# Kernel optimization log

Hardware: AMD Instinct MI355X
Metric: run time of the kernel (lower is better)

Reference implementation:

```python
"""One inference step of a hybrid diffusion / flow-matching trunk (DEPTH layers).

Each layer: adaLN modulation (shift, scale, gate for each of two sub-layers from
SiLU(cond) through a per-layer linear map), sandwich RMSNorm (pre- and post-norm,
post-norm output gated into the residual), a token-mixing sub-layer with two
parallel branches fed by ONE combined input projection:
  A) windowed grouped-query attention (+-WINDOW latent keys) with a learned
     per-head sink logit, 2-D axial rotary on latent tokens, in banded blocks;
  B) short gated convolution mixer y = B * dwconv3(C * h);
each branch projected to D_MODEL, merged by per-channel sigmoid gates computed
from the input, then one output projection; then a SwiGLU channel mixer with a
centred width-3 depthwise convolution on the gate path before the activation.

Group (i), context pass: x_prompt (BATCH, SEQ, D_MODEL), modulated by c_ctx
(D_MODEL,); context queries attend to all context keys (no position); the
convolutions see the context as its own sequence.
Group (ii), denoising step: x_sample (DEC_BATCH, DEC_SEQ, D_MODEL), modulated by
c (DEC_BATCH, D_MODEL); latent queries attend in ONE softmax to the latent keys
within +-WINDOW plus all PAST_LEN cached context keys
  cache_k, cache_v (DEC_BATCH, DEPTH, PAST_LEN, N_KV_HEADS, HEAD_DIM).

Returns (y_prompt, y_sample, new_k, new_v):
  y_prompt     (BATCH, SEQ, D_MODEL)
  y_sample     (DEC_BATCH, DEC_SEQ, D_MODEL)
  new_k, new_v (BATCH, DEPTH, SEQ, N_KV_HEADS, HEAD_DIM)  per-layer context keys / values
"""
import jax, jax.numpy as jnp
from jax import lax

D_MODEL = 4096
BATCH = 32
SEQ = 256
DEPTH = 1
DEC_BATCH = 8
DEC_SEQ = 2048
PAST_LEN = 512

GRID_W = 64
N_HEADS = 32
N_KV_HEADS = 8
HEAD_DIM = D_MODEL // N_HEADS
Q_PER_KV = N_HEADS // N_KV_HEADS
WINDOW = 128
BLOCK = 128
CONV_DIM = D_MODEL // 2
CONV_K = 3
D_FF = 256 * ((8 * D_MODEL // 3 + 255) // 256)
ROPE_THETA = 10000.0
EPS = 1e-6
N_MOD = 6
Q_W = N_HEADS * HEAD_DIM
KV_W = N_KV_HEADS * HEAD_DIM
IN_W = Q_W + 2 * KV_W + 3 * CONV_DIM + 2 * D_MODEL
NEG = -1e30


def _rmsnorm(x, g):
    xf = x.astype(jnp.float32)
    y = xf * lax.rsqrt(jnp.mean(xf * xf, axis=-1, keepdims=True) + EPS)
    return (y * g.astype(jnp.float32)).astype(x.dtype)


def _modulation(cond, w_mod, b_mod):
    m = jax.nn.silu(cond) @ w_mod + b_mod
    return m.reshape(cond.shape[:-1] + (N_MOD, D_MODEL))


def _dwconv3(x, w):
    L = x.shape[1]
    xp = jnp.pad(x, ((0, 0), (1, 1), (0, 0)))
    return xp[:, :L] * w[0] + xp[:, 1:L + 1] * w[1] + xp[:, 2:] * w[2]


def _axial_rope_tables(L):
    rows = L // GRID_W
    row = jnp.repeat(jnp.arange(rows), GRID_W).astype(jnp.float32)
    col = jnp.tile(jnp.arange(GRID_W), rows).astype(jnp.float32)
    n_freq = HEAD_DIM // 4
    inv = ROPE_THETA ** (-jnp.arange(n_freq, dtype=jnp.float32) / n_freq)
    ang = jnp.concatenate([row[:, None] * inv, col[:, None] * inv], axis=-1)
    return jnp.cos(ang), jnp.sin(ang)


def _apply_axial_rope(x, cos, sin):
    B, L, H, _ = x.shape
    nf = HEAD_DIM // 4
    xf = x.astype(jnp.float32).reshape(B, L, H, 2, 2, nf)
    x1, x2 = xf[..., 0, :], xf[..., 1, :]
    c = cos.reshape(L, 1, 2, nf)
    s = sin.reshape(L, 1, 2, nf)
    out = jnp.stack([x1 * c - x2 * s, x1 * s + x2 * c], axis=-2)
    return out.reshape(B, L, H, HEAD_DIM).astype(x.dtype)


def _sink_attend(q_blk, k, v, sink, mask=None):
    B, Q = q_blk.shape[:2]
    qg = q_blk.reshape(B, Q, N_KV_HEADS, Q_PER_KV, HEAD_DIM)
    s = jnp.einsum('bqkgd,btkd->bkgqt', qg, k, preferred_element_type=jnp.float32) * (HEAD_DIM ** -0.5)
    if mask is not None:
        s = jnp.where(mask, s, NEG)
    sk = sink.astype(jnp.float32).reshape(1, N_KV_HEADS, Q_PER_KV, 1, 1)
    m = jnp.maximum(jnp.max(s, axis=-1, keepdims=True), sk)
    p = jnp.exp(s - m)
    p = (p / (jnp.sum(p, axis=-1, keepdims=True) + jnp.exp(sk - m))).astype(v.dtype)
    o = jnp.einsum('bkgqt,btkd->bqkgd', p, v)
    return o.reshape(B, Q, Q_W)


def _context_attention(q, k, v, sink):
    B, S = q.shape[:2]
    nb = S // BLOCK
    qb = q.reshape(B, nb, BLOCK, N_HEADS, HEAD_DIM).transpose(1, 0, 2, 3, 4)
    out = lax.map(lambda qi: _sink_attend(qi, k, v, sink), qb)
    return out.transpose(1, 0, 2, 3).reshape(B, S, Q_W)


def _latent_attention(q, k, v, k_ctx, v_ctx, sink):
    B, L = q.shape[:2]
    P = k_ctx.shape[1]
    nb = L // BLOCK
    pad = ((0, 0), (BLOCK, BLOCK), (0, 0), (0, 0))
    kp = jnp.pad(k, pad)
    vp = jnp.pad(v, pad)
    ctx_mask = jnp.ones((BLOCK, P), dtype=bool)

    def block(b):
        start = b * BLOCK
        qi = lax.dynamic_slice_in_dim(q, start, BLOCK, axis=1)
        kb = lax.dynamic_slice_in_dim(kp, start, 3 * BLOCK, axis=1)
        vb = lax.dynamic_slice_in_dim(vp, start, 3 * BLOCK, axis=1)
        qpos = start + jnp.arange(BLOCK)
        kpos = start - BLOCK + jnp.arange(3 * BLOCK)
        band = ((kpos[None, :] >= 0) & (kpos[None, :] < L)
                & (jnp.abs(qpos[:, None] - kpos[None, :]) <= WINDOW))
        keys = jnp.concatenate([kb, k_ctx], axis=1)
        vals = jnp.concatenate([vb, v_ctx], axis=1)
        mask = jnp.concatenate([band, ctx_mask], axis=1)
        return _sink_attend(qi, keys, vals, sink, mask)

    out = lax.map(block, jnp.arange(nb))
    return out.transpose(1, 0, 2, 3).reshape(B, L, Q_W)


def _layer(x, mod, attend, w_in, w_sconv, w_attn_o, w_conv_o, w_mix_out,
           g_pre_mix, g_post_mix, g_pre_ffn, w_ffn_up, w_ffn_conv, w_ffn_down, g_post_ffn):
    B, L = x.shape[:2]
    shift_a, scale_a, gate_a, shift_f, scale_f, gate_f = [mod[:, i][:, None, :] for i in range(N_MOD)]

    h = _rmsnorm(x, g_pre_mix) * (1 + scale_a) + shift_a
    proj = h @ w_in
    i0 = Q_W
    i1 = i0 + KV_W
    i2 = i1 + KV_W
    i3 = i2 + CONV_DIM
    i4 = i3 + CONV_DIM
    i5 = i4 + CONV_DIM
    i6 = i5 + D_MODEL
    q = proj[..., :i0].reshape(B, L, N_HEADS, HEAD_DIM)
    k = proj[..., i0:i1].reshape(B, L, N_KV_HEADS, HEAD_DIM)
    v = proj[..., i1:i2].reshape(B, L, N_KV_HEADS, HEAD_DIM)
    cb, cc, ch = proj[..., i2:i3], proj[..., i3:i4], proj[..., i4:i5]
    g_att, g_conv = proj[..., i5:i6], proj[..., i6:]

    a = attend(q, k, v)
    sc = cb * _dwconv3(cc * ch, w_sconv)
    merged = jax.nn.sigmoid(g_att) * (a @ w_attn_o) + jax.nn.sigmoid(g_conv) * (sc @ w_conv_o)
    x = x + gate_a * _rmsnorm(merged @ w_mix_out, g_post_mix)

    h = _rmsnorm(x, g_pre_ffn) * (1 + scale_f) + shift_f
    u = h @ w_ffn_up
    gt, val = u[..., :D_FF], u[..., D_FF:]
    f = (jax.nn.silu(_dwconv3(gt, w_ffn_conv)) * val) @ w_ffn_down
    x = x + gate_f * _rmsnorm(f, g_post_ffn)
    return x, k, v


def setup_inputs(seed: int = 0) -> dict:
    key = jax.random.key(seed)
    ks = jax.random.split(key, 24)
    f32 = jnp.float32

    def nrm(k, shape, s):
        return jax.random.normal(k, shape, f32) * s

    def gain(k):
        return 1.0 + 0.05 * jax.random.normal(k, (DEPTH, D_MODEL), f32)

    return {
        'x_prompt': nrm(ks[0], (BATCH, SEQ, D_MODEL), 1.0),
        'x_sample': nrm(ks[1], (DEC_BATCH, DEC_SEQ, D_MODEL), 1.0),
        'cache_k': nrm(ks[2], (DEC_BATCH, DEPTH, PAST_LEN, N_KV_HEADS, HEAD_DIM), 1.0),
        'cache_v': nrm(ks[3], (DEC_BATCH, DEPTH, PAST_LEN, N_KV_HEADS, HEAD_DIM), 1.0),
        'c': nrm(ks[4], (DEC_BATCH, D_MODEL), 1.0),
        'c_ctx': nrm(ks[5], (D_MODEL,), 1.0),
        'w_mod': nrm(ks[6], (DEPTH, D_MODEL, N_MOD * D_MODEL), 0.5 * D_MODEL ** -0.5),
        'b_mod': nrm(ks[7], (DEPTH, N_MOD * D_MODEL), 0.01),
        'g_pre_mix': gain(ks[8]),
        'w_in': nrm(ks[9], (DEPTH, D_MODEL, IN_W), D_MODEL ** -0.5),
        'w_sconv': nrm(ks[10], (DEPTH, CONV_K, CONV_DIM), CONV_K ** -0.5),
        'attn_sink': nrm(ks[11], (DEPTH, N_HEADS), 1.0),
        'w_attn_o': nrm(ks[12], (DEPTH, Q_W, D_MODEL), Q_W ** -0.5),
        'w_conv_o': nrm(ks[13], (DEPTH, CONV_DIM, D_MODEL), CONV_DIM ** -0.5),
        'w_mix_out': nrm(ks[14], (DEPTH, D_MODEL, D_MODEL), D_MODEL ** -0.5),
        'g_post_mix': gain(ks[15]),
        'g_pre_ffn': gain(ks[16]),
        'w_ffn_up': nrm(ks[17], (DEPTH, D_MODEL, 2 * D_FF), D_MODEL ** -0.5),
        'w_ffn_conv': nrm(ks[18], (DEPTH, CONV_K, D_FF), CONV_K ** -0.5),
        'w_ffn_down': nrm(ks[19], (DEPTH, D_FF, D_MODEL), D_FF ** -0.5),
        'g_post_ffn': gain(ks[20]),
    }


def reference(x_prompt, x_sample, cache_k, cache_v, c, c_ctx, w_mod, b_mod, g_pre_mix, w_in,
              w_sconv, attn_sink, w_attn_o, w_conv_o, w_mix_out, g_post_mix, g_pre_ffn,
              w_ffn_up, w_ffn_conv, w_ffn_down, g_post_ffn):
    cos, sin = _axial_rope_tables(x_sample.shape[1])
    xp, xs = x_prompt, x_sample
    new_k, new_v = [], []
    for l in range(DEPTH):
        lw = (w_in[l], w_sconv[l], w_attn_o[l], w_conv_o[l], w_mix_out[l], g_pre_mix[l],
              g_post_mix[l], g_pre_ffn[l], w_ffn_up[l], w_ffn_conv[l], w_ffn_down[l], g_post_ffn[l])
        sink = attn_sink[l]
        mod_ctx = _modulation(c_ctx[None, :], w_mod[l], b_mod[l])
        mod_lat = _modulation(c, w_mod[l], b_mod[l])

        def ctx_attend(q, k, v, sink=sink):
            return _context_attention(q, k, v, sink)

        def lat_attend(q, k, v, sink=sink, k_ctx=cache_k[:, l], v_ctx=cache_v[:, l]):
            return _latent_attention(_apply_axial_rope(q, cos, sin), _apply_axial_rope(k, cos, sin),
                                     v, k_ctx, v_ctx, sink)

        xp, k_l, v_l = _layer(xp, mod_ctx, ctx_attend, *lw)
        xs, _, _ = _layer(xs, mod_lat, lat_attend, *lw)
        new_k.append(k_l)
        new_v.append(v_l)
    k_state = jnp.stack(new_k, axis=1)
    v_state = jnp.stack(new_v, axis=1)
    return (xp, xs, k_state, v_state)
```

## Files before the change

### kernel.hip

```cpp
#include <hip/hip_runtime.h>
#include <cstdio>
#include <cstdint>

constexpr int DM = 4096, NCTX = 8192, NLAT = 16384, MTOT = 24576;
constexpr int INW = 20480, DFF = 11008, UPW = 22016, KVW = 1024, CONVD = 2048, PAST = 512;
constexpr int C_Q = 0, C_K = 4096, C_V = 5120, C_CB = 6144, C_CC = 8192, C_CH = 10240, C_GA = 12288, C_GC = 16384;
constexpr float EPS = 1e-6f;

namespace pg8 {
#define PG8_LAS __attribute__((address_space(3)))
typedef unsigned short bf16_t;
typedef short bf16x8 __attribute__((ext_vector_type(8)));
typedef float f32x4 __attribute__((ext_vector_type(4)));
typedef unsigned u32x4 __attribute__((ext_vector_type(4)));
typedef int i32x4 __attribute__((ext_vector_type(4)));
constexpr int BM = 256, BK = 64, HALF = 128, HTB = HALF * BK * 2  , STAGE_BYTES = 8 * HTB, NXCD = 8, WGM = 8;

__host__ __device__ __forceinline__ int lds_byte(int r, int c) { const int st = (r >> 4) * 2 + (c >> 5), rr = r & 15, cc = c & 31, ob = rr * 64 + cc * 2; return st * 1024 + (ob ^ (((ob >> 9) & 1) << 5)); }
__host__ __device__ __forceinline__ void stage_rc(int b, int& R, int& C) { const int st = b / 1024, sb = b % 1024, swz = sb ^ (((sb >> 9) & 1) << 5); R = (st >> 1) * 16 + swz / 64; C = (st & 1) * 32 + (swz % 64) / 2; }
__host__ __device__ __forceinline__ int perm32(int rho) { const int n = rho >> 4, i = rho & 15; return 8 * (i >> 2) + 4 * n + (i & 3); }

struct Unit { int pm, pn, pnb; };
struct Gemm { const bf16_t* A; const bf16_t* Bt; int M, N, K, lda, kj_t, kj_bytes; };

struct StaticOrder {
    int nM, nN, nwg, G, c;
    __host__ __device__ void init(int M, int N, int G_, int c_) { nM = M / BM; nN = N / BM; nwg = nM * nN; G = G_; c = c_; }
    __host__ __device__ bool next(int i, Unit& u) const {
        const long L = (long)i * G + c; if (L >= nwg) return false;
        int wgid = (int)L; { const int q = nwg / NXCD, r = nwg % NXCD, xcd = wgid % NXCD, off = wgid / NXCD; wgid = (xcd < r ? xcd * (q + 1) : r * (q + 1) + (xcd - r) * q) + off; }
        const int nig = WGM * nN, gid = wgid / nig, fm = gid * WGM, gsz = (nM - fm) < WGM ? (nM - fm) : WGM;
        u.pm = fm + ((wgid % nig) % gsz); u.pn = (wgid % nig) / gsz; u.pnb = u.pn; return true;
    }
    __device__ __forceinline__ void a_ready(const Unit&) const {}
    __device__ __forceinline__ void done(const Unit&) const {}
};
struct GroupOrder {
    int nM, nN, nwg, G, c, split = 1 << 30, off0 = 0, off1 = 0;
    __host__ __device__ void init(int M, int N, int G_, int c_) { nM = M / BM; nN = N / BM; nwg = nM * nN; G = G_; c = c_; }
    __host__ __device__ bool next(int i, Unit& u) const {
        const long L = (long)i * G + c; if (L >= nwg) return false;
        const int w = (int)L, nig = WGM * nN, gid = w / nig, fm = gid * WGM, gsz = (nM - fm) < WGM ? (nM - fm) : WGM;
        u.pm = fm + ((w % nig) % gsz); u.pnb = (w % nig) / gsz; u.pn = u.pnb + (u.pnb < split ? off0 : off1); return true;
    }
    __device__ __forceinline__ void a_ready(const Unit&) const {}
    __device__ __forceinline__ void done(const Unit&) const {}
};

__device__ __forceinline__ unsigned cvt_pk_bf16(float lo, float hi) { unsigned r; asm volatile("v_cvt_pk_bf16_f32 %0, %1, %2" : "=v"(r) : "v"(lo), "v"(hi)); return r; }
__device__ __forceinline__ float bf_lo(unsigned w) { return __uint_as_float(w << 16); }
__device__ __forceinline__ float bf_hi(unsigned w) { return __uint_as_float(w & 0xffff0000u); }
__device__ __forceinline__ u32x4 pack8(const f32x4 v0, const f32x4 v1) { u32x4 w; w.x = cvt_pk_bf16(v0[0], v0[1]); w.y = cvt_pk_bf16(v0[2], v0[3]); w.z = cvt_pk_bf16(v1[0], v1[1]); w.w = cvt_pk_bf16(v1[2], v1[3]); return w; }

struct EpiStore {
    typedef f32x4 acc_t;
    static constexpr bool PERM = true, HAS_MID = false;
    bf16_t* O; int ldc;
    __device__ __forceinline__ void mid(f32x4 (&)[2][2][4][2], const Unit&, int, int, int, int) const {}
    __device__ __forceinline__ void operator()(const f32x4 (&acc)[2][2][4][2], const Unit& u, int wr, int wc, int fr_, int fq_) const {
        int fr = fr_, fq = fq_; asm volatile("" : "+v"(fr), "+v"(fq));
        const int row0 = u.pm * BM + wr * 64 + fr, col0 = u.pn * BM + wc * 32 + 8 * fq;
#pragma unroll
        for (int ai = 0; ai < 2; ++ai)
#pragma unroll
            for (int m = 0; m < 4; ++m) { bf16_t* rowp = O + (size_t)(row0 + ai * HALF + m * 16) * ldc + col0;
#pragma unroll
                for (int bj = 0; bj < 2; ++bj) *(u32x4*)(rowp + bj * HALF) = pack8(acc[ai][bj][m][0], acc[ai][bj][m][1]); }
    }
};

struct EpiIn {
    typedef f32x4 acc_t;
    static constexpr bool PERM = true, HAS_MID = false;
    bf16_t* P; float* newk; float* newv; const float* rcos; const float* rsin;
    __device__ __forceinline__ void mid(f32x4 (&)[2][2][4][2], const Unit&, int, int, int, int) const {}
    __device__ __forceinline__ void operator()(const f32x4 (&acc)[2][2][4][2], const Unit& u, int wr, int wc, int fr_, int fq_) const {
        int fr = fr_, fq = fq_; asm volatile("" : "+v"(fr), "+v"(fq));
        const int row0 = u.pm * BM + wr * 64 + fr, col0 = u.pn * BM + wc * 32 + 8 * fq;
        const bool rope = (u.pn < 20) && (u.pm >= 32);
        const bool kout = (u.pm < 32) && (u.pn >= 16) && (u.pn < 20);
        const bool vout = (u.pm < 32) && (u.pn >= 20) && (u.pn < 24);
#pragma unroll
        for (int ai = 0; ai < 2; ++ai)
#pragma unroll
            for (int m = 0; m < 4; ++m) {
                const int row = row0 + ai * HALF + m * 16;
                f32x4 cs = (f32x4){1.f, 1.f, 1.f, 1.f}, sn = (f32x4){0.f, 0.f, 0.f, 0.f};
                if (rope) { const int pos = (row - NCTX) & 2047; cs = *(const f32x4*)(rcos + pos * 64 + 16 * wc + 4 * fq); sn = *(const f32x4*)(rsin + pos * 64 + 16 * wc + 4 * fq); }
                bf16_t* rowp = P + (size_t)row * INW + col0;
#pragma unroll
                for (int bj = 0; bj < 2; ++bj) {
                    f32x4 v0 = acc[ai][bj][m][0], v1 = acc[ai][bj][m][1];
                    if (kout) { float* kp = newk + (size_t)row * KVW + (u.pn - 16) * 256 + bj * HALF + 64 * (wc >> 1) + 16 * (wc & 1) + 4 * fq; *(f32x4*)kp = v0; *(f32x4*)(kp + 32) = v1; }
                    if (vout) { float* vp = newv + (size_t)row * KVW + (u.pn - 20) * 256 + bj * HALF + wc * 32 + 8 * fq; *(f32x4*)vp = v0; *(f32x4*)(vp + 4) = v1; }
                    if (rope) { const f32x4 o0 = v0 * cs - v1 * sn, o1 = v0 * sn + v1 * cs; v0 = o0; v1 = o1; }
                    __builtin_nontemporal_store(pack8(v0, v1), (u32x4*)(rowp + bj * HALF));
                }
            }
    }
};


struct EpiIn8 {
    typedef i32x4 acc_t;
    static constexpr bool PERM = true, HAS_MID = false;
    bf16_t* P; const float* sa; const float* sb; const float* rcos; const float* rsin;
    __device__ __forceinline__ void mid(i32x4 (&)[2][2][4][2], const Unit&, int, int, int, int) const {}
    __device__ __forceinline__ void operator()(const i32x4 (&acc)[2][2][4][2], const Unit& u, int wr, int wc, int fr_, int fq_) const {
        int fr = fr_, fq = fq_; asm volatile("" : "+v"(fr), "+v"(fq));
        const int row0 = u.pm * BM + wr * 64 + fr, col0 = u.pn * BM + wc * 32 + 8 * fq, bcol0 = u.pnb * BM + wc * 32 + 8 * fq;
        const bool rope = (u.pn < 16) && (u.pm >= 32);
        f32x4 cb[2][2];
#pragma unroll
        for (int bj = 0; bj < 2; ++bj)
#pragma unroll
            for (int n = 0; n < 2; ++n) cb[bj][n] = *(const f32x4*)(sb + bcol0 + bj * HALF + 4 * n);
#pragma unroll
        for (int ai = 0; ai < 2; ++ai)
#pragma unroll
            for (int m = 0; m < 4; ++m) {
                const int row = row0 + ai * HALF + m * 16; const float ra = sa[row];
                f32x4 cs = (f32x4){1.f, 1.f, 1.f, 1.f}, sn = (f32x4){0.f, 0.f, 0.f, 0.f};
                if (rope) { const int pos = (row - NCTX) & 2047; cs = *(const f32x4*)(rcos + pos * 64 + 16 * wc + 4 * fq); sn = *(const f32x4*)(rsin + pos * 64 + 16 * wc + 4 * fq); }
                bf16_t* rowp = P + (size_t)row * INW + col0;
#pragma unroll
                for (int bj = 0; bj < 2; ++bj) {
                    f32x4 v0 = __builtin_convertvector(acc[ai][bj][m][0], f32x4) * cb[bj][0] * ra, v1 = __builtin_convertvector(acc[ai][bj][m][1], f32x4) * cb[bj][1] * ra;
                    if (rope) { const f32x4 o0 = v0 * cs - v1 * sn, o1 = v0 * sn + v1 * cs; v0 = o0; v1 = o1; }
                    __builtin_nontemporal_store(pack8(v0, v1), (u32x4*)(rowp + bj * HALF));
                }
            }
    }
};

struct EpiMerge {
    typedef f32x4 acc_t;
    static constexpr bool PERM = true, HAS_MID = true;
    const bf16_t* P; bf16_t* O;
    __device__ __forceinline__ void mid(f32x4 (&acc)[2][2][4][2], const Unit& u, int wr, int wc, int fr_, int fq_) const {
        int fr = fr_, fq = fq_; asm volatile("" : "+v"(fr), "+v"(fq));
        const int row0 = u.pm * BM + wr * 64 + fr, col0 = u.pn * BM + wc * 32 + 8 * fq;
#pragma unroll
        for (int ai = 0; ai < 2; ++ai)
#pragma unroll
            for (int m = 0; m < 4; ++m) { const bf16_t* gp = P + (size_t)(row0 + ai * HALF + m * 16) * INW + col0;
#pragma unroll
                for (int bj = 0; bj < 2; ++bj) {
                    const u32x4 ga = *(const u32x4*)(gp + C_GA + bj * HALF), gc = *(const u32x4*)(gp + C_GC + bj * HALF);
#pragma unroll
                    for (int e = 0; e < 4; ++e) {
                        const float a0 = bf_lo(ga[e]), a1 = bf_hi(ga[e]), c0 = bf_lo(gc[e]), c1 = bf_hi(gc[e]);
                        const float r0 = (1.f + __expf(-c0)) * __builtin_amdgcn_rcpf(1.f + __expf(-a0)), r1 = (1.f + __expf(-c1)) * __builtin_amdgcn_rcpf(1.f + __expf(-a1));
                        acc[ai][bj][m][e >> 1][(e & 1) * 2] *= r0; acc[ai][bj][m][e >> 1][(e & 1) * 2 + 1] *= r1;
                    }
                }
                if (m == 3) asm volatile("" ::: "memory");
            }
    }
    __device__ __forceinline__ void operator()(const f32x4 (&acc)[2][2][4][2], const Unit& u, int wr, int wc, int fr_, int fq_) const {
        int fr = fr_, fq = fq_; asm volatile("" : "+v"(fr), "+v"(fq));
        const int row0 = u.pm * BM + wr * 64 + fr, col0 = u.pn * BM + wc * 32 + 8 * fq;
#pragma unroll
        for (int ai = 0; ai < 2; ++ai)
#pragma unroll
            for (int m = 0; m < 4; ++m) { const int row = row0 + ai * HALF + m * 16; const bf16_t* gp = P + (size_t)row * INW + col0 + C_GC; bf16_t* rowp = O + (size_t)row * DM + col0;
#pragma unroll
                for (int bj = 0; bj < 2; ++bj) {
                    const u32x4 gc = *(const u32x4*)(gp + bj * HALF);
                    f32x4 v0 = acc[ai][bj][m][0], v1 = acc[ai][bj][m][1];
                    v0[0] *= __builtin_amdgcn_rcpf(1.f + __expf(-bf_lo(gc[0]))); v0[1] *= __builtin_amdgcn_rcpf(1.f + __expf(-bf_hi(gc[0])));
                    v0[2] *= __builtin_amdgcn_rcpf(1.f + __expf(-bf_lo(gc[1]))); v0[3] *= __builtin_amdgcn_rcpf(1.f + __expf(-bf_hi(gc[1])));
                    v1[0] *= __builtin_amdgcn_rcpf(1.f + __expf(-bf_lo(gc[2]))); v1[1] *= __builtin_amdgcn_rcpf(1.f + __expf(-bf_hi(gc[2])));
                    v1[2] *= __builtin_amdgcn_rcpf(1.f + __expf(-bf_lo(gc[3]))); v1[3] *= __builtin_amdgcn_rcpf(1.f + __expf(-bf_hi(gc[3])));
                    *(u32x4*)(rowp + bj * HALF) = pack8(v0, v1);
                }
            }
    }
};


struct EpiT1 {
    typedef i32x4 acc_t;
    static constexpr bool PERM = true, HAS_MID = false;
    const bf16_t* P; bf16_t* O; const float* sa; const float* sb;
    __device__ __forceinline__ void mid(i32x4 (&)[2][2][4][2], const Unit&, int, int, int, int) const {}
    __device__ __forceinline__ void operator()(const i32x4 (&acc)[2][2][4][2], const Unit& u, int wr, int wc, int fr_, int fq_) const {
        int fr = fr_, fq = fq_; asm volatile("" : "+v"(fr), "+v"(fq));
        const int row0 = u.pm * BM + wr * 64 + fr, col0 = u.pn * BM + wc * 32 + 8 * fq;
        f32x4 cb[2][2];
#pragma unroll
        for (int bj = 0; bj < 2; ++bj)
#pragma unroll
            for (int n = 0; n < 2; ++n) cb[bj][n] = *(const f32x4*)(sb + col0 + bj * HALF + 4 * n);
#pragma unroll
        for (int ai = 0; ai < 2; ++ai)
#pragma unroll
            for (int m = 0; m < 4; ++m) { const int row = row0 + ai * HALF + m * 16; const float ra = sa[row]; const bf16_t* gp = P + (size_t)row * INW + col0 + C_GA; bf16_t* rowp = O + (size_t)row * DM + col0;
#pragma unroll
                for (int bj = 0; bj < 2; ++bj) {
                    const u32x4 ga = __builtin_nontemporal_load((const u32x4*)(gp + bj * HALF));
                    f32x4 v0 = __builtin_convertvector(acc[ai][bj][m][0], f32x4) * cb[bj][0] * ra, v1 = __builtin_convertvector(acc[ai][bj][m][1], f32x4) * cb[bj][1] * ra;
                    v0[0] *= __builtin_amdgcn_rcpf(1.f + __expf(-bf_lo(ga[0]))); v0[1] *= __builtin_amdgcn_rcpf(1.f + __expf(-bf_hi(ga[0])));
                    v0[2] *= __builtin_amdgcn_rcpf(1.f + __expf(-bf_lo(ga[1]))); v0[3] *= __builtin_amdgcn_rcpf(1.f + __expf(-bf_hi(ga[1])));
                    v1[0] *= __builtin_amdgcn_rcpf(1.f + __expf(-bf_lo(ga[2]))); v1[1] *= __builtin_amdgcn_rcpf(1.f + __expf(-bf_hi(ga[2])));
                    v1[2] *= __builtin_amdgcn_rcpf(1.f + __expf(-bf_lo(ga[3]))); v1[3] *= __builtin_amdgcn_rcpf(1.f + __expf(-bf_hi(ga[3])));
                    *(u32x4*)(rowp + bj * HALF) = pack8(v0, v1);
                }
            }
    }
};
struct EpiMerge2 {
    typedef f32x4 acc_t;
    static constexpr bool PERM = true, HAS_MID = false;
    const bf16_t* P; bf16_t* O;
    __device__ __forceinline__ void mid(f32x4 (&)[2][2][4][2], const Unit&, int, int, int, int) const {}
    __device__ __forceinline__ void operator()(const f32x4 (&acc)[2][2][4][2], const Unit& u, int wr, int wc, int fr_, int fq_) const {
        int fr = fr_, fq = fq_; asm volatile("" : "+v"(fr), "+v"(fq));
        const int row0 = u.pm * BM + wr * 64 + fr, col0 = u.pn * BM + wc * 32 + 8 * fq;
#pragma unroll
        for (int ai = 0; ai < 2; ++ai)
#pragma unroll
            for (int m = 0; m < 4; ++m) { const int row = row0 + ai * HALF + m * 16; const bf16_t* gp = P + (size_t)row * INW + col0 + C_GC; bf16_t* rowp = O + (size_t)row * DM + col0;
#pragma unroll
                for (int bj = 0; bj < 2; ++bj) {
                    const u32x4 gc = __builtin_nontemporal_load((const u32x4*)(gp + bj * HALF)), tp = *(const u32x4*)(rowp + bj * HALF);
                    f32x4 v0 = acc[ai][bj][m][0], v1 = acc[ai][bj][m][1];
                    v0[0] = bf_lo(tp[0]) + v0[0] * __builtin_amdgcn_rcpf(1.f + __expf(-bf_lo(gc[0]))); v0[1] = bf_hi(tp[0]) + v0[1] * __builtin_amdgcn_rcpf(1.f + __expf(-bf_hi(gc[0])));
                    v0[2] = bf_lo(tp[1]) + v0[2] * __builtin_amdgcn_rcpf(1.f + __expf(-bf_lo(gc[1]))); v0[3] = bf_hi(tp[1]) + v0[3] * __builtin_amdgcn_rcpf(1.f + __expf(-bf_hi(gc[1])));
                    v1[0] = bf_lo(tp[2]) + v1[0] * __builtin_amdgcn_rcpf(1.f + __expf(-bf_lo(gc[2]))); v1[1] = bf_hi(tp[2]) + v1[1] * __builtin_amdgcn_rcpf(1.f + __expf(-bf_hi(gc[2])));
                    v1[2] = bf_lo(tp[3]) + v1[2] * __builtin_amdgcn_rcpf(1.f + __expf(-bf_lo(gc[3]))); v1[3] = bf_hi(tp[3]) + v1[3] * __builtin_amdgcn_rcpf(1.f + __expf(-bf_hi(gc[3])));
                    *(u32x4*)(rowp + bj * HALF) = pack8(v0, v1);
                }
            }
    }
};

struct EpiVal {
    typedef i32x4 acc_t;
    static constexpr bool PERM = true, HAS_MID = false;
    bf16_t* V; const float* sa; const float* sb;
    __device__ __forceinline__ void mid(i32x4 (&)[2][2][4][2], const Unit&, int, int, int, int) const {}
    __device__ __forceinline__ void operator()(const i32x4 (&acc)[2][2][4][2], const Unit& u, int wr, int wc, int fr_, int fq_) const {
        int fr = fr_, fq = fq_; asm volatile("" : "+v"(fr), "+v"(fq));
        const int row0 = u.pm * BM + wr * 64 + fr, col0 = u.pn * BM + wc * 32 + 8 * fq;
        f32x4 cb[2][2];
#pragma unroll
        for (int bj = 0; bj < 2; ++bj)
#pragma unroll
            for (int n = 0; n < 2; ++n) cb[bj][n] = *(const f32x4*)(sb + col0 + bj * HALF + 4 * n);
#pragma unroll
        for (int ai = 0; ai < 2; ++ai)
#pragma unroll
            for (int m = 0; m < 4; ++m) { const int row = row0 + ai * HALF + m * 16; const float ra = sa[row]; bf16_t* rowp = V + (size_t)row * DFF + col0;
#pragma unroll
                for (int bj = 0; bj < 2; ++bj) __builtin_nontemporal_store(pack8(__builtin_convertvector(acc[ai][bj][m][0], f32x4) * cb[bj][0] * ra, __builtin_convertvector(acc[ai][bj][m][1], f32x4) * cb[bj][1] * ra), (u32x4*)(rowp + bj * HALF)); }
    }
};
struct EpiUp {
    typedef f32x4 acc_t;
    static constexpr bool PERM = true, HAS_MID = false;
    bf16_t* F; const bf16_t* VAL; const float* wconv; float* sbg; PG8_LAS float* halo;
    __device__ __forceinline__ void mid(f32x4 (&)[2][2][4][2], const Unit&, int, int, int, int) const {}
    __device__ __forceinline__ void operator()(const f32x4 (&acc)[2][2][4][2], const Unit& u, int wr, int wc, int fr_, int fq_) const {
        int fr = fr_, fq = fq_; asm volatile("" : "+v"(fr), "+v"(fq));
        const int colh = wc * 32 + 8 * fq, ch0 = u.pn * 256 + colh;
#pragma unroll
        for (int ai = 0; ai < 2; ++ai) { const int sp = 2 * ai + wr;
#pragma unroll
            for (int bj = 0; bj < 2; ++bj) {
                if (fr == 0)  { *(PG8_LAS f32x4*)(halo + (0 * 4 + sp) * 256 + bj * HALF + colh) = acc[ai][bj][0][0]; *(PG8_LAS f32x4*)(halo + (0 * 4 + sp) * 256 + bj * HALF + colh + 4) = acc[ai][bj][0][1]; }
                if (fr == 15) { *(PG8_LAS f32x4*)(halo + (1 * 4 + sp) * 256 + bj * HALF + colh) = acc[ai][bj][3][0]; *(PG8_LAS f32x4*)(halo + (1 * 4 + sp) * 256 + bj * HALF + colh + 4) = acc[ai][bj][3][1]; } } }
        asm volatile("s_waitcnt lgkmcnt(0)" ::: "memory"); __builtin_amdgcn_s_barrier(); asm volatile("" ::: "memory");
        if (u.pm >= 32) {
#pragma unroll
            for (int bj = 0; bj < 2; ++bj) {
                if (wr == 0 && fr < 2) { float* p = sbg + ((size_t)u.pm * 4 + fr) * DFF + ch0 + bj * HALF; *(f32x4*)p = acc[0][bj][0][0]; *(f32x4*)(p + 4) = acc[0][bj][0][1]; }
                if (wr == 1 && fr >= 14) { float* p = sbg + ((size_t)u.pm * 4 + 2 + (fr - 14)) * DFF + ch0 + bj * HALF; *(f32x4*)p = acc[1][bj][3][0]; *(f32x4*)(p + 4) = acc[1][bj][3][1]; } }
        }
#define DPP_F(oldv, srcv, ctrl) __builtin_bit_cast(float, __builtin_amdgcn_update_dpp(__builtin_bit_cast(int, (float)(oldv)), __builtin_bit_cast(int, (float)(srcv)), (ctrl), 0xf, 0xf, false))
#pragma unroll
        for (int bj = 0; bj < 2; ++bj) {
            f32x4 w0[2], w1[2], w2[2];
#pragma unroll
            for (int n = 0; n < 2; ++n) { const float* wp = wconv + ch0 + bj * HALF + 4 * n; w0[n] = *(const f32x4*)wp; w1[n] = *(const f32x4*)(wp + DFF); w2[n] = *(const f32x4*)(wp + 2 * DFF); }
#pragma unroll
            for (int ai = 0; ai < 2; ++ai) { const int sp = 2 * ai + wr;
                f32x4 hup[2], hdn[2];
#pragma unroll
                for (int n = 0; n < 2; ++n) {
                    hup[n] = (sp > 0) ? *(const PG8_LAS f32x4*)(halo + (1 * 4 + sp - 1) * 256 + bj * HALF + colh + 4 * n) : (f32x4){0.f, 0.f, 0.f, 0.f};
                    hdn[n] = (sp < 3) ? *(const PG8_LAS f32x4*)(halo + (0 * 4 + sp + 1) * 256 + bj * HALF + colh + 4 * n) : (f32x4){0.f, 0.f, 0.f, 0.f}; }
#pragma unroll
                for (int m = 0; m < 4; ++m) {
                    const size_t off = (size_t)(u.pm * BM + ai * HALF + wr * 64 + m * 16 + fr) * DFF + ch0 + bj * HALF;
                    const u32x4 vp = __builtin_nontemporal_load((const u32x4*)(VAL + off));
                    f32x4 o[2];
#pragma unroll
                    for (int n = 0; n < 2; ++n)
#pragma unroll
                        for (int j = 0; j < 4; ++j) {
                            const float g = acc[ai][bj][m][n][j];
                            float ub, db;
                            if (m > 0) ub = DPP_F(0.f, acc[ai][bj][m > 0 ? m - 1 : 0][n][j], 0x121); else ub = hup[n][j];
                            if (m < 3) db = DPP_F(0.f, acc[ai][bj][m < 3 ? m + 1 : 3][n][j], 0x12f); else db = hdn[n][j];
                            const float up = DPP_F(ub, g, 0x111), dn = DPP_F(db, g, 0x101);
                            const float cv = w0[n][j] * up + w1[n][j] * g + w2[n][j] * dn;
                            const unsigned vw = vp[2 * n + (j >> 1)]; const float vl = (j & 1) ? bf_hi(vw) : bf_lo(vw);
                            o[n][j] = cv * __builtin_amdgcn_rcpf(1.f + __expf(-cv)) * vl;
                        }
                    __builtin_nontemporal_store(pack8(o[0], o[1]), (u32x4*)(F + off));
                }
            }
        }
#undef DPP_F
    }
};

template <class Epi, class Sched, bool ALIGN_EPI, bool I8 = false>
__device__ __forceinline__ void gemm_phase(PG8_LAS unsigned char* lds, const Gemm g, const Sched& S, const Epi& E, const int tid) {
    typedef typename Epi::acc_t acc_t;
    const int wid = __builtin_amdgcn_readfirstlane(tid >> 6), lane = tid & 63, wr = wid >> 2, wc = wid & 3, fr = lane & 15, fq = lane >> 4;
    const int K = g.K, rbA = I8 ? g.lda : g.lda * 2, rbB = I8 ? K : K * 2, nt = rbB / (BK * 2);
    unsigned voffA[2], voffB[2];
#pragma unroll
    for (int i = 0; i < 2; ++i) { int R, C; stage_rc(tid * 16 + i * 8192, R, C); const int Rb = Epi::PERM ? ((R & ~31) + perm32(R & 31)) : R;
        voffA[i] = (unsigned)(R * rbA + C * 2); voffB[i] = (unsigned)(Rb * rbB + C * 2); }
    const size_t kstep = (size_t)(BK * 2);
    const size_t hstepA = (size_t)HALF * rbA, hstepB = (size_t)HALF * rbB;
    const size_t tstepA = 2 * hstepA, tstepB = 2 * hstepB;
    const unsigned ldsw = (unsigned)wid * 1024u;
    const int aoff = lds_byte(wr * 64 + fr, fq * 8), boff = lds_byte(wc * 32 + fr, fq * 8);
#define PG8_KOFF(kt) ((size_t)(kt) * kstep + (((kt) >= g.kj_t) ? (size_t)g.kj_bytes : (size_t)0))
#define PG8_SA(b, h) (((b) * 2 + (h)) * HTB)
#define PG8_SB(b, h) ((4 + (b) * 2 + (h)) * HTB)
#define PG8_STAGE(bufoff, gbase, voff) do { _Pragma("unroll") for (int _i = 0; _i < 2; ++_i) \
        __builtin_amdgcn_global_load_lds((const unsigned*)((const char*)(gbase) + (voff)[_i]), (PG8_LAS unsigned*)(lds + (bufoff) + ldsw + _i * 8192), 16, 0, 0); } while (0)
#define PG8_LDA(dst, b, h) do { _Pragma("unroll") for (int m = 0; m < 4; ++m) _Pragma("unroll") for (int k = 0; k < 2; ++k) dst[m][k] = *(const PG8_LAS bf16x8*)(lds + PG8_SA(b, h) + aoff + m * 2048 + k * 1024); } while (0)
#define PG8_LDB(dst, b, h) do { _Pragma("unroll") for (int n = 0; n < 2; ++n) _Pragma("unroll") for (int k = 0; k < 2; ++k) dst[n][k] = *(const PG8_LAS bf16x8*)(lds + PG8_SB(b, h) + boff + n * 2048 + k * 1024); } while (0)
#define PG8_MMA(ai, bj, At, Bt) do { __builtin_amdgcn_s_setprio(1); _Pragma("unroll") for (int m = 0; m < 4; ++m) _Pragma("unroll") for (int n = 0; n < 2; ++n) _Pragma("unroll") for (int k = 0; k < 2; ++k) { \
        if constexpr (I8) acc[ai][bj][m][n] = __builtin_amdgcn_mfma_i32_16x16x64_i8(__builtin_bit_cast(i32x4, Bt[n][k]), __builtin_bit_cast(i32x4, At[m][k]), acc[ai][bj][m][n], 0, 0, 0); \
        else acc[ai][bj][m][n] = __builtin_amdgcn_mfma_f32_16x16x32_bf16(Bt[n][k], At[m][k], acc[ai][bj][m][n], 0, 0, 0); } __builtin_amdgcn_s_setprio(0); } while (0)
#define PG8_WAIT_V(n) asm volatile("s_waitcnt vmcnt(" #n ")" ::: "memory")
#define PG8_WAIT_L(n) asm volatile("s_waitcnt lgkmcnt(" #n ")" ::: "memory")
#define PG8_BAR __builtin_amdgcn_s_barrier()
#define PG8_SCHED __builtin_amdgcn_sched_barrier(0)
    Unit cur, nxt; int ui = 0;
    if (!S.next(0, cur)) return;
    acc_t acc[2][2][4][2];
#pragma unroll
    for (int a = 0; a < 2; ++a)
#pragma unroll
        for (int b = 0; b < 2; ++b)
#pragma unroll
            for (int m = 0; m < 4; ++m)
#pragma unroll
                for (int n = 0; n < 2; ++n) acc[a][b][m][n] = (acc_t){0, 0, 0, 0};
    bf16x8 At[4][2], B0[2][2], B1[2][2];
    const char* cA = (const char*)g.A + (size_t)cur.pm * tstepA; const char* cB = (const char*)g.Bt + (size_t)cur.pnb * tstepB;
    S.a_ready(cur);
    PG8_STAGE(PG8_SB(0, 0), cB, voffB); PG8_STAGE(PG8_SB(0, 1), cB + hstepB, voffB); PG8_STAGE(PG8_SA(0, 0), cA, voffA); PG8_STAGE(PG8_SA(0, 1), cA + hstepA, voffA);
    if (wr == 1) PG8_BAR;
    PG8_WAIT_V(2); PG8_BAR;
    PG8_STAGE(PG8_SB(1, 0), cB + kstep, voffB); PG8_STAGE(PG8_SA(1, 0), cA + kstep, voffA); PG8_STAGE(PG8_SB(1, 1), cB + hstepB + kstep, voffB);
    PG8_WAIT_V(6); PG8_BAR;
    for (;;) {
        const bool has_next = S.next(ui + 1, nxt);
        const char* nA = has_next ? (const char*)g.A + (size_t)nxt.pm * tstepA : cA; const char* nB = has_next ? (const char*)g.Bt + (size_t)nxt.pnb * tstepB : cB;
        for (int t = 0; t < nt; t += 2) {
            const bool last = (t == nt - 2);
            if constexpr (Epi::HAS_MID) { if (t == g.kj_t) E.mid(acc, cur, wr, wc, fr, fq); }
            const char* a1 = cA + PG8_KOFF(t + 1);
            const char* a2 = last ? nA : cA + PG8_KOFF(t + 2); const char* b2 = last ? nB : cB + (size_t)(t + 2) * kstep;
            const char* a3 = a2 + kstep; const char* b3 = b2 + kstep;
            if (last && has_next) S.a_ready(nxt);
            PG8_LDB(B0, 0, 0); PG8_LDB(B1, 0, 1); PG8_SCHED; PG8_LDA(At, 0, 0); PG8_STAGE(PG8_SA(1, 1), a1 + hstepA, voffA);
            PG8_WAIT_V(8); PG8_WAIT_L(0); PG8_BAR; PG8_MMA(0, 0, At, B0); PG8_MMA(0, 1, At, B1); PG8_BAR; PG8_SCHED;
            PG8_LDA(At, 0, 1); PG8_STAGE(PG8_SB(0, 0), b2, voffB); PG8_STAGE(PG8_SB(0, 1), b2 + hstepB, voffB); PG8_STAGE(PG8_SA(0, 0), a2, voffA);
            PG8_WAIT_V(8); PG8_WAIT_L(0); PG8_BAR; PG8_MMA(1, 0, At, B0); PG8_MMA(1, 1, At, B1); PG8_BAR; PG8_SCHED;
            PG8_LDB(B0, 1, 0); PG8_LDB(B1, 1, 1); PG8_SCHED; PG8_LDA(At, 1, 0); PG8_STAGE(PG8_SA(0, 1), a2 + hstepA, voffA);
            PG8_WAIT_V(8); PG8_WAIT_L(0); PG8_BAR; PG8_MMA(0, 0, At, B0); PG8_MMA(0, 1, At, B1); PG8_BAR; PG8_SCHED;
            PG8_LDA(At, 1, 1); PG8_STAGE(PG8_SB(1, 0), b3, voffB); PG8_STAGE(PG8_SB(1, 1), b3 + hstepB, voffB); PG8_STAGE(PG8_SA(1, 0), a3, voffA);
            PG8_WAIT_V(8); PG8_WAIT_L(0); PG8_BAR; PG8_MMA(1, 0, At, B0); PG8_MMA(1, 1, At, B1); PG8_BAR; PG8_SCHED;
        }
        if constexpr (ALIGN_EPI) { if (wr == 0) PG8_BAR; }
        E(acc, cur, wr, wc, fr, fq); S.done(cur);
        if (!has_next) break;
#pragma unroll
        for (int a = 0; a < 2; ++a)
#pragma unroll
            for (int b = 0; b < 2; ++b)
#pragma unroll
                for (int m = 0; m < 4; ++m)
#pragma unroll
                    for (int n = 0; n < 2; ++n) acc[a][b][m][n] = (acc_t){0, 0, 0, 0};
        cur = nxt; cA = nA; cB = nB; ++ui;
        if constexpr (ALIGN_EPI) { if (wr == 1) PG8_BAR; }
    }
    PG8_WAIT_V(0);
    if constexpr (!ALIGN_EPI) { if (wr == 0) PG8_BAR; }
    PG8_BAR;
#undef PG8_KOFF
#undef PG8_SA
#undef PG8_SB
#undef PG8_STAGE
#undef PG8_LDA
#undef PG8_LDB
#undef PG8_MMA
#undef PG8_WAIT_V
#undef PG8_WAIT_L
#undef PG8_BAR
#undef PG8_SCHED
}
}

namespace att {
typedef unsigned short bf16_t;
using bf16x8 = __attribute__((ext_vector_type(8))) short;
using s16x4  = __attribute__((ext_vector_type(4))) short;
using f32x16 = __attribute__((ext_vector_type(16))) float;
using u32x4  = __attribute__((ext_vector_type(4))) unsigned;
constexpr int D = 128, KVBLK = 64;
constexpr float SCALE = 0.088388347648318440f, THR = 8.f;
constexpr int SHM_V = KVBLK * D * 2, SHM_K = KVBLK * D * 2, SHM_ATTN = 2 * SHM_V + 2 * SHM_K + 8 * 64 * 4;
#define KSWZ(row, colB) ((row) * 256 + ((colB) ^ (((row) & 7) << 4)))
#define SBAR() __builtin_amdgcn_sched_barrier(0)
__device__ __forceinline__ int crow(int r, int hi) { return (r & 3) + 8 * (r >> 2) + 4 * hi; }
__device__ __forceinline__ unsigned cvtpk(float lo, float hi) { unsigned r; asm volatile("v_cvt_pk_bf16_f32 %0, %1, %2" : "=v"(r) : "v"(lo), "v"(hi)); return r; }
__device__ __forceinline__ bf16x8 ld8(const bf16_t* p) { return *reinterpret_cast<const bf16x8*>(p); }

__device__ __forceinline__ void partialSM(f32x16& p0, f32x16& p1, float& m_reg, float& mn, float& alpha) {
  constexpr float C = SCALE * 1.4426950408889634f;
  float pmax = p0[0];
#pragma unroll
  for (int r = 1; r < 16; ++r) pmax = fmaxf(pmax, p0[r]);
#pragma unroll
  for (int r = 0; r < 16; ++r) pmax = fmaxf(pmax, p1[r]);
  { auto rr = __builtin_amdgcn_permlane32_swap(__float_as_uint(pmax), __float_as_uint(pmax), false, false);
    pmax = fmaxf(__uint_as_float(rr[0]), __uint_as_float(rr[1])); }
  if (__builtin_expect(__all(pmax - m_reg <= THR / SCALE), 1)) { mn = m_reg; alpha = 1.f; }
  else { mn = fmaxf(m_reg, pmax); alpha = __builtin_amdgcn_exp2f((m_reg - mn) * C); m_reg = mn; }
  float mnC = -mn * C;
#pragma unroll
  for (int r = 0; r < 16; ++r) p0[r] = fmaf(p0[r], C, mnC);
#pragma unroll
  for (int r = 0; r < 16; ++r) p1[r] = fmaf(p1[r], C, mnC);
#pragma unroll
  for (int r = 0; r < 16; ++r) p0[r] = __builtin_amdgcn_exp2f(p0[r]);
}
__device__ __forceinline__ void finishSM(f32x16& p0, f32x16& p1, float alpha, float& l_reg, bf16x8& pa0, bf16x8& pa1, bf16x8& pa2, bf16x8& pa3) {
#pragma unroll
  for (int r = 0; r < 16; ++r) p1[r] = __builtin_amdgcn_exp2f(p1[r]);
  float ps = 0;
#pragma unroll
  for (int r = 0; r < 16; ++r) ps += p0[r];
#pragma unroll
  for (int r = 0; r < 16; ++r) ps += p1[r];
  { auto rr = __builtin_amdgcn_permlane32_swap(__float_as_uint(ps), __float_as_uint(ps), false, false);
    ps = __uint_as_float(rr[0]) + __uint_as_float(rr[1]); }
  l_reg = l_reg * alpha + ps;
#define PK4(P, BASE, OUT) do { unsigned a0 = cvtpk(P[BASE + 0], P[BASE + 1]), a1 = cvtpk(P[BASE + 2], P[BASE + 3]);   \
    unsigned b0 = cvtpk(P[BASE + 4], P[BASE + 5]), b1 = cvtpk(P[BASE + 6], P[BASE + 7]);                              \
    auto r0 = __builtin_amdgcn_permlane32_swap(a0, b0, false, false); auto r1 = __builtin_amdgcn_permlane32_swap(a1, b1, false, false); \
    u32x4 w = {r0[0], r1[0], r0[1], r1[1]}; OUT = *reinterpret_cast<bf16x8*>(&w); } while (0)
  PK4(p0, 0, pa0); PK4(p0, 8, pa1); PK4(p1, 0, pa2); PK4(p1, 8, pa3);
#undef PK4
}
__device__ __forceinline__ void qkt(f32x16& p0, f32x16& p1, const char* Ks, const bf16x8* qr, int r32, int hi) {
  p0 = f32x16{}; p1 = f32x16{};
#pragma unroll
  for (int d0 = 0; d0 < 8; ++d0) { int cb = (d0 * 16 + hi * 8) * 2;
    bf16x8 b0 = *reinterpret_cast<const bf16x8*>(Ks + KSWZ(r32, cb));
    bf16x8 b1 = *reinterpret_cast<const bf16x8*>(Ks + KSWZ(32 + r32, cb));
    p0 = __builtin_amdgcn_mfma_f32_32x32x16_bf16(b0, qr[d0], p0, 0, 0, 0);
    p1 = __builtin_amdgcn_mfma_f32_32x32x16_bf16(b1, qr[d0], p1, 0, 0, 0); }
}
__device__ __forceinline__ int v_st(int k, int c) { const int kk = (k & ~0xC) | ((k & 4) << 1) | ((k & 8) >> 1); return ((kk >> 3) * 4 + (c >> 5)) * 512 + ((kk & 7) * 32 + (c & 31)) * 2; }
__device__ __forceinline__ int v_rd_base(int lane) { return ((lane & 3) << 3) | (((lane >> 2) & 3) << 6) | (((lane >> 4) & 1) << 5) | (((lane >> 5) & 1) << 8); }
constexpr int v_rd_off(int d0, int ks, int half) { return d0 * 512 + ks * 4096 + half * 2048; }
template <int OFF> __device__ __forceinline__ s16x4 tr_read(int vb) {
  s16x4 r; asm volatile("ds_read_b64_tr_b16 %0, %1 offset:%2" : "=&v"(r) : "v"(vb), "i"(OFF) : "memory"); return r;
}
template <int D0> __device__ __forceinline__ void pv_one(f32x16& od, int vb, bf16x8 pa0, bf16x8 pa1, bf16x8 pa2, bf16x8 pa3) {
  const s16x4 l0 = tr_read<v_rd_off(D0, 0, 0)>(vb), h0 = tr_read<v_rd_off(D0, 0, 1)>(vb), l1 = tr_read<v_rd_off(D0, 1, 0)>(vb), h1 = tr_read<v_rd_off(D0, 1, 1)>(vb);
  const s16x4 l2 = tr_read<v_rd_off(D0, 2, 0)>(vb), h2 = tr_read<v_rd_off(D0, 2, 1)>(vb), l3 = tr_read<v_rd_off(D0, 3, 0)>(vb), h3 = tr_read<v_rd_off(D0, 3, 1)>(vb);
  asm volatile("s_waitcnt lgkmcnt(0)" ::: "memory"); SBAR();
#define PK(L, H) (bf16x8){L[0], L[1], L[2], L[3], H[0], H[1], H[2], H[3]}
  od = __builtin_amdgcn_mfma_f32_32x32x16_bf16(pa0, PK(l0, h0), od, 0, 0, 0);
  od = __builtin_amdgcn_mfma_f32_32x32x16_bf16(pa1, PK(l1, h1), od, 0, 0, 0);
  od = __builtin_amdgcn_mfma_f32_32x32x16_bf16(pa2, PK(l2, h2), od, 0, 0, 0);
  od = __builtin_amdgcn_mfma_f32_32x32x16_bf16(pa3, PK(l3, h3), od, 0, 0, 0);
#undef PK
}
__device__ __forceinline__ void pv_d0(f32x16* o, int vb, bf16x8 pa0, bf16x8 pa1, bf16x8 pa2, bf16x8 pa3) {
  pv_one<0>(o[0], vb, pa0, pa1, pa2, pa3); pv_one<1>(o[1], vb, pa0, pa1, pa2, pa3); pv_one<2>(o[2], vb, pa0, pa1, pa2, pa3); pv_one<3>(o[3], vb, pa0, pa1, pa2, pa3);
}
__device__ __forceinline__ void band_mask(f32x16& p0, f32x16& p1, int dq, int hi) {
#pragma unroll
  for (int r = 0; r < 16; ++r) { const int d = dq - crow(r, hi); if (d > 128 || d < -128) p0[r] = -1e30f; const int d2 = d - 32; if (d2 > 128 || d2 < -128) p1[r] = -1e30f; }
}

struct Src { const bf16_t* KA; const bf16_t* VA; int nA; const bf16_t* KB; const bf16_t* VB; int nB; int qpos0, kpos0, masked; };

__device__ __forceinline__ void attn_unit(const bf16_t* __restrict__ Qw, bf16_t* __restrict__ Ow, const Src S, float sink, char* lds, const int tid, const int ldo) {
  const int wid = tid >> 6, lane = tid & 63, r32 = lane & 31, hi = lane >> 5;
  char* V_lds = lds; char* K_lds = lds + 2 * SHM_V;
  float* ws = (float*)(lds + 2 * SHM_V + 2 * SHM_K) + wid * 64; float* li_l = ws; float* al_l = ws + 32;
  float m_reg = sink * (1.f / SCALE), l_reg = 1.f; f32x16 o[4] = {}; bf16x8 qr[8];
#pragma unroll
  for (int d0 = 0; d0 < 8; ++d0) qr[d0] = ld8(Qw + d0 * 16);
  const int sr = tid >> 4, sc = (tid & 15) * 8, vst0 = v_st(sr, sc), vst1 = v_st(32 + sr, sc);
  const int vb0 = (int)(uintptr_t)V_lds + v_rd_base(lane);
  const int qpos = S.qpos0 + 32 * (wid & 3) + r32;
  struct { bf16x8 vs0, vs1, ks0, ks1; } sr_[2];
#define SLOAD(i, t) do { const int _t = (t); const bool _a = _t < S.nA; const int _ld = _a ? KVW : INW; \
    const size_t _o = _a ? (size_t)_t * (64 * KVW) : (size_t)(_t - S.nA) * ((size_t)64 * INW); \
    const bf16_t* _k = (_a ? S.KA : S.KB) + _o + (size_t)sr * _ld + sc; const bf16_t* _v = (_a ? S.VA : S.VB) + _o + (size_t)sr * _ld + sc; \
    sr_[i].vs0 = ld8(_v); sr_[i].vs1 = ld8(_v + (size_t)32 * _ld); sr_[i].ks0 = ld8(_k); sr_[i].ks1 = ld8(_k + (size_t)32 * _ld); } while (0)
#define SWRITE(b, i) do { *(bf16x8*)(V_lds + (b) * SHM_V + vst0) = sr_[i].vs0;          \
    *(bf16x8*)(V_lds + (b) * SHM_V + vst1) = sr_[i].vs1; int kc = sc * 2;               \
    *(bf16x8*)(K_lds + (b) * SHM_K + KSWZ(sr, kc)) = sr_[i].ks0;                       \
    *(bf16x8*)(K_lds + (b) * SHM_K + KSWZ(32 + sr, kc)) = sr_[i].ks1; } while (0)
#define SWAIT() asm volatile("s_waitcnt vmcnt(4)" ::: "memory")
#define RESC(a) do { if (__any((a) < 1.f)) { if (hi == 0) al_l[r32] = (a); asm volatile("s_waitcnt lgkmcnt(0)" ::: "memory"); \
    _Pragma("unroll") for (int d = 0; d < 4; ++d) _Pragma("unroll") for (int r = 0; r < 16; ++r) o[d][r] *= al_l[crow(r, hi)]; } } while (0)
#define MASK(P0, P1, t) do { const int _t = (t); if (S.masked && _t >= S.nA) { const int _kp0 = S.kpos0 + 64 * (_t - S.nA); \
    if ((_kp0 >> 7) != (S.qpos0 >> 7)) band_mask(P0, P1, qpos - _kp0, hi); } } while (0)
  f32x16 pA0, pA1, pB0, pB1; float mnA, mnB, alA, alB; bf16x8 pa0, pa1, pa2, pa3; const int NT = S.nA + S.nB;
  constexpr int SE = 0, SO = 1;
  SLOAD(SE, 0); asm volatile("s_waitcnt vmcnt(0)" ::: "memory"); SWRITE(0, SE); __syncthreads();
  qkt(pA0, pA1, K_lds, qr, r32, hi); MASK(pA0, pA1, 0); partialSM(pA0, pA1, m_reg, mnA, alA);
  SLOAD(SO, 1); if (2 < NT) SLOAD(SE, 2);
  SWAIT(); SWRITE(1, SO); __syncthreads();
  for (int j = 1; j + 1 < NT; j += 2) {
    SBAR(); qkt(pB0, pB1, K_lds + SHM_K, qr, r32, hi);
    finishSM(pA0, pA1, alA, l_reg, pa0, pa1, pa2, pa3); SBAR();
    SLOAD(SO, j + 2); SBAR();
    pv_d0(o, vb0, pa0, pa1, pa2, pa3); MASK(pB0, pB1, j); partialSM(pB0, pB1, m_reg, mnB, alB);
    __syncthreads(); SWAIT(); SWRITE(0, SE);
    RESC(alB); __syncthreads();
    SBAR(); qkt(pA0, pA1, K_lds, qr, r32, hi);
    finishSM(pB0, pB1, alB, l_reg, pa0, pa1, pa2, pa3); SBAR();
    if (j + 3 < NT) SLOAD(SE, j + 3); SBAR();
    pv_d0(o, vb0 + (int)SHM_V, pa0, pa1, pa2, pa3); MASK(pA0, pA1, j + 1); partialSM(pA0, pA1, m_reg, mnA, alA);
    __syncthreads(); SWAIT(); SWRITE(1, SO);
    RESC(alA); __syncthreads();
  }
  SBAR(); qkt(pB0, pB1, K_lds + SHM_K, qr, r32, hi);
  finishSM(pA0, pA1, alA, l_reg, pa0, pa1, pa2, pa3); SBAR();
  pv_d0(o, vb0, pa0, pa1, pa2, pa3); MASK(pB0, pB1, NT - 1); partialSM(pB0, pB1, m_reg, mnB, alB);
  __syncthreads(); RESC(alB);
  finishSM(pB0, pB1, alB, l_reg, pa0, pa1, pa2, pa3); SBAR();
  pv_d0(o, vb0 + (int)SHM_V, pa0, pa1, pa2, pa3);
  if (hi == 0) li_l[r32] = l_reg; asm volatile("s_waitcnt lgkmcnt(0)" ::: "memory");
  float rli[16];
#pragma unroll
  for (int r = 0; r < 16; ++r) rli[r] = __builtin_amdgcn_rcpf(li_l[crow(r, hi)]);
  { char* stg = lds + SHM_ATTN + wid * 4096;
#pragma unroll
    for (int p = 0; p < 2; ++p) {
#pragma unroll
      for (int rr = 0; rr < 8; ++rr) { const int r = 8 * p + rr, lrow = (rr & 3) + 8 * (rr >> 2) + 4 * hi;
#pragma unroll
        for (int d0 = 0; d0 < 4; ++d0) *(bf16_t*)(stg + lrow * 256 + (d0 * 32 + r32) * 2) = (bf16_t)(cvtpk(o[d0][r] * rli[r], 0.f) & 0xffffu); }
      asm volatile("s_waitcnt lgkmcnt(0)" ::: "memory");
#pragma unroll
      for (int k = 0; k < 4; ++k) { const int row = 4 * k + (lane >> 4), chunk = lane & 15;
        const u32x4 v = *(const u32x4*)(stg + row * 256 + chunk * 16);
        *(u32x4*)(Ow + (size_t)(16 * p + row) * ldo + chunk * 8) = v; }
      asm volatile("s_waitcnt lgkmcnt(0)" ::: "memory");
    } }
#undef SLOAD
#undef SWRITE
#undef SWAIT
#undef RESC
#undef MASK
}
}

#ifndef MK_N_LAUNCHES
#define MK_N_LAUNCHES 1
#endif
constexpr int N_PHASES = 11;
constexpr int N_LAUNCHES = MK_N_LAUNCHES;
constexpr int NWAVES = 8;

constexpr size_t MiB = 1u << 20;
constexpr size_t WS_CTL = 0, CTL_ZERO_BYTES = 196608;
constexpr size_t WS_MOD = 1 * MiB;
constexpr size_t WS_ROPE = 2 * MiB;
constexpr size_t WS_CK = 4 * MiB, WS_CV = 12 * MiB;
constexpr size_t WS_WCAT = 20 * MiB;
constexpr size_t WS_WA8 = 36 * MiB;
constexpr size_t WS_SB3 = 52 * MiB;
constexpr size_t WS_WMIX = 68 * MiB;
constexpr size_t WS_WUP = 100 * MiB;
constexpr size_t WS_WUP8 = 186 * MiB;
constexpr size_t WS_SB2 = 229 * MiB;
constexpr size_t WS_WDN = 272 * MiB;
constexpr size_t WS_H = 358 * MiB;
constexpr size_t WS_WIN = 550 * MiB;
constexpr size_t WS_H8 = 614 * MiB;
constexpr size_t WS_PROJ = 710 * MiB;
constexpr size_t WS_VAL = WS_PROJ;
constexpr size_t WS_F = 1226 * MiB;
constexpr size_t WS_SBG = 1742 * MiB;
constexpr size_t WS_W8 = 1670 * MiB;
constexpr size_t WS_SA = 1718 * MiB, WS_SB = WS_SA + 131072;
constexpr size_t WS_END = 1760 * MiB;
static_assert(WS_WCAT + (size_t)4096 * 2048 * 2 <= WS_WA8 && WS_WA8 + (size_t)4096 * 4096 <= WS_SB3 && WS_SB3 + 4096 * 4 <= WS_WMIX && WS_WMIX + (size_t)4096 * 4096 * 2 <= WS_WUP && WS_WUP + (size_t)DFF * 4096 * 2 <= WS_WUP8 && WS_WUP8 + (size_t)DFF * 4096 <= WS_SB2 && WS_SB2 + DFF * 4 <= WS_WDN &&
              WS_WDN + (size_t)4096 * DFF * 2 <= WS_H && WS_H + (size_t)MTOT * DM * 2 <= WS_WIN && WS_WIN + (size_t)8192 * 4096 * 2 <= WS_H8 && WS_H8 + (size_t)MTOT * DM <= WS_PROJ && WS_W8 + (size_t)12288 * 4096 <= WS_SA && WS_SB + 12288 * 4 <= WS_SBG &&
              WS_PROJ + (size_t)MTOT * INW * 2 <= WS_W8 && WS_VAL + (size_t)MTOT * DFF * 2 <= WS_F && WS_F + (size_t)MTOT * DFF * 2 <= WS_SBG && WS_SBG + (size_t)96 * 4 * DFF * 4 <= WS_END && WS_CV + 8 * MiB <= WS_WCAT, "d_ws map");
constexpr int CW_BAR = 4096;
constexpr int CW_CMAX = 16384;
constexpr int CW_CMAX2 = CW_CMAX + 12288;
constexpr int CW_CMAX3 = CW_CMAX2 + 11008;
static_assert((CW_BAR + 3456) <= CW_CMAX && (CW_CMAX3 + 4096) * 4 <= (int)CTL_ZERO_BYTES, "control words inside the per-call memset");
constexpr size_t O_NK = (size_t)MTOT * DM, O_NV = O_NK + (size_t)NCTX * KVW, O_END = O_NV + (size_t)NCTX * KVW;

constexpr int RING_BYTES = 131072, MISC_OFF = RING_BYTES + 320, LDS_BYTES = 147456;

#define LAS __attribute__((address_space(3)))
typedef unsigned short bf16;
typedef float f32x4 __attribute__((ext_vector_type(4)));
typedef unsigned u32x4 __attribute__((ext_vector_type(4)));
typedef unsigned u32x2 __attribute__((ext_vector_type(2)));

#define XB_TMO      128
#define XB_XCNT(j)  (256  + 64 * (j))
#define XB_XSUB(j)  (1280 + 64 * (j))
#define XB_XGEN(j)  (2304 + 64 * (j))
#define XB_TOP      3328
#define XB_TOPGEN   3392
#define XCD_BAR_WORDS 3456
#define XB_SPIN_CAP (1u << 22)
__device__ __forceinline__ unsigned xb_ld(unsigned* p)              { return __hip_atomic_load(p, __ATOMIC_RELAXED, __HIP_MEMORY_SCOPE_AGENT); }
__device__ __forceinline__ unsigned xb_add(unsigned* p, unsigned v) { return __hip_atomic_fetch_add(p, v, __ATOMIC_RELAXED, __HIP_MEMORY_SCOPE_AGENT); }
__device__ __forceinline__ unsigned xb_xcc_id() { return (unsigned)__builtin_amdgcn_s_getreg((3 << 11) | 20) & 0xFu; }
#define XB_SPIN(cond, bar) do { unsigned _sp = 0; while (cond) { __builtin_amdgcn_s_sleep(1); \
    if ((++_sp & 255u) == 0u) { if (xb_ld(&(bar)[XB_TMO])) break; if (_sp > XB_SPIN_CAP) { atomicAdd(&(bar)[XB_TMO], 1u); break; } } } } while (0)
struct XcdBarrier { unsigned* bar; unsigned x; volatile LAS unsigned* st; };
__device__ __forceinline__ XcdBarrier xcd_barrier_post(unsigned* bar, volatile LAS unsigned* st, const int tid) {
    XcdBarrier b; b.bar = bar; b.x = xb_xcc_id(); b.st = st;
    if (tid == 0) (void)xb_add(&bar[XB_XCNT(b.x)], 1u);
    return b;
}
__device__ __forceinline__ void xcd_barrier_complete(unsigned* bar, unsigned x, unsigned& nloc, unsigned& nx) {
    const unsigned G = gridDim.x * gridDim.y * gridDim.z;
    unsigned sum, cnt, mine, sp = 0u;
    for (;;) {
        sum = 0u; cnt = 0u; mine = 0u;
#pragma unroll
        for (unsigned j = 0; j < 16; ++j) { const unsigned c = xb_ld(&bar[XB_XCNT(j)]); sum += c; cnt += (c > 0u) ? 1u : 0u; mine = (j == x) ? c : mine; }
        if (sum == G) break;
        __builtin_amdgcn_s_sleep(1);
        if ((++sp & 255u) == 0u) { if (xb_ld(&bar[XB_TMO])) break; if (sp > XB_SPIN_CAP) { atomicAdd(&bar[XB_TMO], 1u); break; } }
    }
    nloc = mine > 0u ? mine : 1u; nx = cnt > 0u ? cnt : 1u;
}
__device__ __forceinline__ void xcd_barrier(const XcdBarrier& b, const int tid) {
    asm volatile("s_waitcnt vmcnt(0)" ::: "memory");
    __syncthreads();
    if (tid == 0) {
        unsigned* bar = b.bar;
        __builtin_amdgcn_s_waitcnt(0);
        unsigned nloc = b.st[0], nx = b.st[1];
        if (nloc == 0u) { xcd_barrier_complete(bar, b.x, nloc, nx); b.st[0] = nloc; b.st[1] = nx; }
        const unsigned old = xb_add(&bar[XB_XSUB(b.x)], 1u);
        const unsigned gen = old / nloc;
        if (old + 1u == (gen + 1u) * nloc) {
            __builtin_amdgcn_fence(__ATOMIC_RELEASE, "agent");
            asm volatile("s_waitcnt vmcnt(0)" ::: "memory");
            const unsigned og = xb_add(&bar[XB_TOP], 1u);
            const unsigned tg = og / nx;
            if (og + 1u == (tg + 1u) * nx) xb_add(&bar[XB_TOPGEN], 1u);
            else XB_SPIN(xb_ld(&bar[XB_TOPGEN]) == tg, bar);
            __builtin_amdgcn_fence(__ATOMIC_ACQUIRE, "agent");
            xb_add(&bar[XB_XGEN(b.x)], 1u);
            asm volatile("s_waitcnt vmcnt(0)" ::: "memory");
        } else {
            XB_SPIN(xb_ld(&bar[XB_XGEN(b.x)]) == gen, bar);
            __builtin_amdgcn_fence(__ATOMIC_ACQUIRE, "agent");
            asm volatile("s_waitcnt vmcnt(0)" ::: "memory");
        }
    }
    __syncthreads();
}

__device__ __forceinline__ int lane_id() { int l; asm volatile("v_mbcnt_lo_u32_b32 %0, -1, 0\n\tv_mbcnt_hi_u32_b32 %0, -1, %0" : "=v"(l)); return l; }
__device__ __forceinline__ float wave_sum(float v) {
#pragma unroll
    for (int o = 1; o < 64; o <<= 1) v += __shfl_xor(v, o);
    return v;
}
__device__ __forceinline__ unsigned pk2(float lo, float hi) { return pg8::cvt_pk_bf16(lo, hi); }
__device__ __forceinline__ void unpack8(const u32x4 w, float (&f)[8]) {
#pragma unroll
    for (int e = 0; e < 4; ++e) { f[2 * e] = pg8::bf_lo(w[e]); f[2 * e + 1] = pg8::bf_hi(w[e]); }
}
__device__ __forceinline__ u32x4 pack8f(const float (&f)[8]) { u32x4 w; w.x = pk2(f[0], f[1]); w.y = pk2(f[2], f[3]); w.z = pk2(f[4], f[5]); w.w = pk2(f[6], f[7]); return w; }

struct Args { const float* in[21]; float* out; unsigned char* ws; int ph_lo, ph_hi; };
static_assert(sizeof(Args) == 21 * 8 + 8 + 8 + 8, "Args has no padding");
typedef const __attribute__((address_space(4))) Args* KA;
__device__ __forceinline__ KA launder(KA p) { asm volatile("" : "+s"(p)); return p; }
enum { I_XP = 0, I_XS, I_CK, I_CV, I_C, I_CCTX, I_WMOD, I_BMOD, I_GPREMIX, I_WIN, I_WSCONV, I_SINK, I_WAO, I_WCO, I_WMIX, I_GPOSTMIX, I_GPREFFN, I_WUP, I_WFCONV, I_WDN, I_GPOSTFFN };

__device__ __forceinline__ void p0_mod(KA a, unsigned char* lds_g, int tid, int G) {
    LAS float* sT = (LAS float*)lds_g;
    LAS float* red = (LAS float*)(lds_g + 49152);
    const float* w_mod = a->in[I_WMOD]; const float* b_mod = a->in[I_BMOD]; const float* cv = a->in[I_C]; const float* cctx = a->in[I_CCTX];
    float* mod = (float*)(a->ws + WS_MOD);
    const int cg = tid % 24, rg = tid / 24;
    for (int cbk = blockIdx.x; cbk < 256; cbk += G) {
        f32x4 acc[9];
#pragma unroll
        for (int s = 0; s < 9; ++s) acc[s] = (f32x4){0.f, 0.f, 0.f, 0.f};
        for (int kc = 0; kc < 4; ++kc) {
            __syncthreads();
            for (int idx = tid; idx < 9 * 1024; idx += NWAVES * 64) { const int s = idx >> 10, k = idx & 1023;
                const float c = (s == 0) ? cctx[kc * 1024 + k] : cv[(s - 1) * DM + kc * 1024 + k];
                sT[k * 12 + s] = c / (1.f + expf(-c)); }
            __syncthreads();
            if (tid < 504) {
                const float* wp = w_mod + (size_t)(kc * 1024) * 24576 + cbk * 96 + cg * 4;
#pragma unroll 4
                for (int kk = rg; kk < 1024; kk += 21) {
                    const f32x4 w = __builtin_nontemporal_load((const f32x4*)(wp + (size_t)kk * 24576));
                    const f32x4 s0 = *(const LAS f32x4*)(sT + kk * 12), s1 = *(const LAS f32x4*)(sT + kk * 12 + 4), s2 = *(const LAS f32x4*)(sT + kk * 12 + 8);
                    acc[0] += w * s0.x; acc[1] += w * s0.y; acc[2] += w * s0.z; acc[3] += w * s0.w;
                    acc[4] += w * s1.x; acc[5] += w * s1.y; acc[6] += w * s1.z; acc[7] += w * s1.w; acc[8] += w * s2.x;
                }
            }
        }
        if (tid < 504) {
#pragma unroll
            for (int s = 0; s < 9; ++s) *(LAS f32x4*)(red + (rg * 9 + s) * 96 + cg * 4) = acc[s];
        }
        __syncthreads();
        for (int o = tid; o < 9 * 96; o += NWAVES * 64) { const int s = o / 96, cc = o % 96; float sum = 0.f;
            for (int r2 = 0; r2 < 21; ++r2) sum += red[(r2 * 9 + s) * 96 + cc];
            const int col = cbk * 96 + cc, mi = col >> 12, c = col & 4095; float v = sum + b_mod[col];
            if (mi == 1) v = a->in[I_GPREMIX][c] * (1.f + v); else if (mi == 2) v *= a->in[I_GPOSTMIX][c]; else if (mi == 4) v = a->in[I_GPREFFN][c] * (1.f + v); else if (mi == 5) v *= a->in[I_GPOSTFFN][c];
            mod[(size_t)s * 24576 + col] = v; }
        __syncthreads();
    }
}
__device__ __forceinline__ int cvt_rowmap(int n, int rowmap) {
    if (rowmap == 1) { int r = n; if (n < 5120) { const int d = n & 127; r = (n & ~127) | ((d & 64) | ((d & 16) << 1) | ((d & 8) << 1) | ((d & 4) << 1) | ((d & 32) >> 3) | (d & 3)); }
        return r - 4096; }
    return n;
}
__device__ __forceinline__ int w8_row(int n) {
    if (n < 4096) { const int d = n & 127; return (n & ~127) | ((d & 64) | ((d & 16) << 1) | ((d & 8) << 1) | ((d & 4) << 1) | ((d & 32) >> 3) | (d & 3)); }
    return n - 8192;
}
struct CvtItem { const float* W; bf16* dst; int N, ldk, koff, kb, nb, rowmap; };
__device__ __forceinline__ CvtItem cvt_decode(KA a, int it) {
    constexpr int I_IN = 64 * 80, I_AO = 64 * 16, I_CO = 32 * 16, I_MX = 64 * 16, I_UP = 64 * 86;
    CvtItem c; int r = it, nbn; c.koff = 0; c.rowmap = 0;
    if (r < I_IN) { c.W = a->in[I_WIN]; c.N = INW; c.dst = (bf16*)(a->ws + WS_WIN); c.ldk = 4096; nbn = 80; c.rowmap = 1; }
    else if ((r -= I_IN) < I_AO) { c.W = a->in[I_WAO]; c.N = 4096; c.dst = (bf16*)(a->ws + WS_WCAT); c.ldk = 2048; nbn = 16; c.rowmap = 3; }
    else if ((r -= I_AO) < I_CO) { c.W = a->in[I_WCO]; c.N = 4096; c.dst = (bf16*)(a->ws + WS_WCAT); c.ldk = 2048; nbn = 16; }
    else if ((r -= I_CO) < I_MX) { c.W = a->in[I_WMIX]; c.N = 4096; c.dst = (bf16*)(a->ws + WS_WMIX); c.ldk = 4096; nbn = 16; }
    else if ((r -= I_MX) < I_UP) { c.W = a->in[I_WUP]; c.N = UPW; c.dst = (bf16*)(a->ws + WS_WUP); c.ldk = 4096; nbn = 86; c.rowmap = 2; }
    else { r -= I_UP; c.W = a->in[I_WDN]; c.N = 4096; c.dst = (bf16*)(a->ws + WS_WDN); c.ldk = DFF; nbn = 16; }
    c.kb = r / nbn; c.nb = r % nbn; return c;
}
#define CVT_LOAD(V, C) do { const float* _s = (C).W + (size_t)((C).kb * 64 + wave * 8) * (C).N + (C).nb * 256 + 4 * lane; \
        _Pragma("unroll") for (int j = 0; j < 8; ++j) V[j] = __builtin_nontemporal_load((const f32x4*)(_s + (size_t)j * (C).N)); } while (0)
#define CVT_PUT(V, C, T) do { _Pragma("unroll") for (int i = 0; i < 4; ++i) { u32x4 w; w.x = pk2(V[0][i], V[1][i]); w.y = pk2(V[2][i], V[3][i]); w.z = pk2(V[4][i], V[5][i]); w.w = pk2(V[6][i], V[7][i]); \
            *(LAS u32x4*)((T) + (4 * lane + i) * 144 + wave * 16) = w; } \
        __syncthreads(); \
        _Pragma("unroll") for (int q = 0; q < 4; ++q) { const int idx = q * 512 + tid, row = idx >> 3, ch = idx & 7; \
            const u32x4 w = *(const LAS u32x4*)((T) + row * 144 + ch * 16); \
            u32x4* _d = (u32x4*)((C).dst + (size_t)cvt_rowmap((C).nb * 256 + row, (C).rowmap) * (C).ldk + (C).koff + (C).kb * 64 + ch * 8); \
            if ((C).rowmap != 1) __builtin_nontemporal_store(w, _d); else *_d = w; } } while (0)
#define CVT_AMAX(V, C, T) do { f32x4 _m = (f32x4){0.f, 0.f, 0.f, 0.f}; _Pragma("unroll") for (int j = 0; j < 8; ++j) _m = __builtin_elementwise_max(_m, __builtin_elementwise_abs(V[j])); \
        *(LAS f32x4*)((T) + wave * 1024 + lane * 16) = _m; __syncthreads(); \
        if (tid < 256) { float _x = 0.f; _Pragma("unroll") for (int w_ = 0; w_ < 8; ++w_) _x = fmaxf(_x, *(const LAS float*)((T) + w_ * 1024 + tid * 4)); \
            atomicMax((unsigned*)(a->ws + WS_CTL) + ((C).rowmap == 1 ? CW_CMAX + w8_row((C).nb * 256 + tid) : (C).rowmap == 2 ? CW_CMAX2 + ((C).nb - 43) * 256 + tid : CW_CMAX3 + (C).nb * 256 + tid), __float_as_uint(_x)); } } while (0)
#define CVT_ITEM(V, C, T) do { if (((C).rowmap == 1 && ((C).nb < 16 || (C).nb >= 48)) || ((C).rowmap == 2 && (C).nb >= 43) || (C).rowmap == 3) CVT_AMAX(V, C, T); else CVT_PUT(V, C, T); } while (0)
__device__ __forceinline__ void p0_convert(KA a, int vcu, int G, int wave, int lane, int tid, int gtid, int NGT, LAS unsigned char* L) {
    constexpr int NIT = 64 * 80 + 64 * 16 + 32 * 16 + 64 * 16 + 64 * 86 + 172 * 16;
    { f32x4 va[8], vb[8]; CvtItem ca, cb; int it = vcu; LAS unsigned char* T0 = L; LAS unsigned char* T1 = L + 36864;
      __syncthreads();
      if (it < NIT) { ca = cvt_decode(a, it); CVT_LOAD(va, ca); }
      for (; it < NIT; it += 2 * G) {
          const int i2 = it + G, i3 = it + 2 * G;
          if (i2 < NIT) { cb = cvt_decode(a, i2); CVT_LOAD(vb, cb); }
          CVT_ITEM(va, ca, T0);
          if (i3 < NIT) { ca = cvt_decode(a, i3); CVT_LOAD(va, ca); }
          if (i2 < NIT) CVT_ITEM(vb, cb, T1);
      }
      __syncthreads(); }
    { const float* ck = a->in[I_CK]; const float* cvv = a->in[I_CV]; bf16* ckb = (bf16*)(a->ws + WS_CK); bf16* cvb = (bf16*)(a->ws + WS_CV);
      constexpr int NCH = 8 * PAST * KVW / 8;
      for (int i = gtid; i < 2 * NCH; i += NGT) {
          const bool isk = i < NCH; const int j = isk ? i : i - NCH; const float* s = (isk ? ck : cvv) + (size_t)j * 8;
          const f32x4 x0 = *(const f32x4*)s, x1 = *(const f32x4*)(s + 4);
          if (isk) { const int d = (j * 8) & 127; const size_t rowb = (size_t)(j * 8) & ~(size_t)127;
              const int p = (d & 64) | ((d & 16) << 1) | ((d & 8) << 1) | ((d & 32) >> 3);
              u32x2 w0, w1; w0.x = pk2(x0[0], x0[1]); w0.y = pk2(x0[2], x0[3]); w1.x = pk2(x1[0], x1[1]); w1.y = pk2(x1[2], x1[3]);
              *(u32x2*)(ckb + rowb + p) = w0; *(u32x2*)(ckb + rowb + p + 8) = w1; }
          else { u32x4 w; w.x = pk2(x0[0], x0[1]); w.y = pk2(x0[2], x0[3]); w.z = pk2(x1[0], x1[1]); w.w = pk2(x1[2], x1[3]); *(u32x4*)(cvb + (size_t)j * 8) = w; }
      } }
    { float* rc = (float*)(a->ws + WS_ROPE); float* rs = rc + 2048 * 64;
      for (int i = gtid; i < 2048 * 64; i += NGT) { const int pos = i >> 6, af = i & 63, axis = af >> 5, f = af & 31;
          const float inv = (float)pow(10000.0, -(double)f / 32.0); const float p = (float)(axis ? (pos & 63) : (pos >> 6)); const float ang = p * inv;
          rc[i] = (float)cos((double)ang); rs[i] = (float)sin((double)ang); } }
}
__device__ __forceinline__ const float* x_row(KA a, int row) { return row < NCTX ? a->in[I_XP] + (size_t)row * DM : a->in[I_XS] + (size_t)(row - NCTX) * DM; }
__device__ __forceinline__ int set_of(int row) { return row < NCTX ? 0 : 1 + ((row - NCTX) >> 11); }
template <int NV> __device__ __forceinline__ void fill_mod_lds(KA a, LAS float* L, int setLo, int setHi, const int (&vi)[NV], int tid) {
    const float* mod = (const float*)(a->ws + WS_MOD);
    for (int idx = tid; idx < 2 * NV * 1024; idx += NWAVES * 64) { const int bank = idx / (NV * 1024), v = (idx / 1024) % NV, c4 = idx & 1023;
        *(LAS f32x4*)(L + (size_t)((bank * NV + v) * 4096 + 4 * c4)) = *(const f32x4*)(mod + (size_t)(bank ? setHi : setLo) * 24576 + vi[v] * DM + 4 * c4); }
    __syncthreads();
}
#define LOADX(X, r) do { const float* _p = x_row(a, (r)) + 8 * lane; _Pragma("unroll") for (int j = 0; j < 8; ++j) { X[j][0] = __builtin_nontemporal_load((const f32x4*)(_p + 512 * j)); X[j][1] = __builtin_nontemporal_load((const f32x4*)(_p + 512 * j + 4)); } } while (0)
#define LOADY(Y, base, r) do { const bf16* _p = (base) + (size_t)(r) * DM + 8 * lane; _Pragma("unroll") for (int j = 0; j < 8; ++j) Y[j] = *(const u32x4*)(_p + 512 * j); } while (0)
#define LOADO(X, r) do { const float* _p = a->out + (size_t)(r) * DM + 8 * lane; _Pragma("unroll") for (int j = 0; j < 8; ++j) { X[j][0] = *(const f32x4*)(_p + 512 * j); X[j][1] = *(const f32x4*)(_p + 512 * j + 4); } } while (0)
__device__ __forceinline__ float ssq_x(const f32x4 (&x)[8][2]) { float ss = 0.f;
#pragma unroll
    for (int j = 0; j < 8; ++j)
#pragma unroll
        for (int h = 0; h < 2; ++h) ss += (x[j][h][0] * x[j][h][0] + x[j][h][1] * x[j][h][1]) + (x[j][h][2] * x[j][h][2] + x[j][h][3] * x[j][h][3]);
    return ss; }
__device__ __forceinline__ float ssq_y(const u32x4 (&yp)[8]) { float ss = 0.f;
#pragma unroll
    for (int j = 0; j < 8; ++j) { float y[8]; unpack8(yp[j], y);
#pragma unroll
        for (int e = 0; e < 8; ++e) ss += y[e] * y[e]; }
    return ss; }
__device__ __forceinline__ void p1_row(KA a, f32x4 (&x)[8][2], int row, const LAS float* L, int setLo, int lane) {
    const float rstd = rsqrtf(wave_sum(ssq_x(x)) * (1.f / DM) + EPS);
    const LAS float* Lb = L + (set_of(row) == setLo ? 0 : 2 * 4096) + 8 * lane; bf16* hrow = (bf16*)(a->ws + WS_H) + (size_t)row * DM + 8 * lane;
    float amax = 0.f;
#pragma unroll
    for (int j = 0; j < 8; ++j) {
#pragma unroll
        for (int h = 0; h < 2; ++h) { const int c = 512 * j + 4 * h; x[j][h] = (x[j][h] * rstd) * *(const LAS f32x4*)(Lb + c) + *(const LAS f32x4*)(Lb + 4096 + c);
            const f32x4 ab = __builtin_elementwise_abs(x[j][h]); amax = fmaxf(amax, fmaxf(fmaxf(ab[0], ab[1]), fmaxf(ab[2], ab[3]))); }
        *(u32x4*)(hrow + 512 * j) = pg8::pack8(x[j][0], x[j][1]); }
#pragma unroll
    for (int o = 1; o < 64; o <<= 1) amax = fmaxf(amax, __shfl_xor(amax, o));
    const float sa = amax > 0.f ? amax * (1.f / 127.f) : 1.f, inv = 1.f / sa;
    if (lane == 0) ((float*)(a->ws + WS_SA))[row] = sa;
    signed char* qrow = (signed char*)(a->ws + WS_H8) + (size_t)row * DM + 8 * lane;
#pragma unroll
    for (int j = 0; j < 8; ++j) { unsigned w[2];
#pragma unroll
        for (int h = 0; h < 2; ++h) { const f32x4 q = x[j][h] * inv;
            const int q0 = (int)rintf(q[0]), q1 = (int)rintf(q[1]), q2 = (int)rintf(q[2]), q3 = (int)rintf(q[3]);
            w[h] = (unsigned)(q0 & 255) | ((unsigned)(q1 & 255) << 8) | ((unsigned)(q2 & 255) << 16) | ((unsigned)(q3 & 255) << 24); }
        u32x2 pw; pw.x = w[0]; pw.y = w[1]; *(u32x2*)(qrow + 512 * j) = pw; }
}
template <int WHICH> __device__ __forceinline__ void p1_w8(KA a, int vcu, int G, int wave, int lane, int tid, LAS unsigned char* T) {
    constexpr int NBN = WHICH == 0 ? 48 : WHICH == 1 ? 43 : 16, N = WHICH == 0 ? INW : WHICH == 1 ? UPW : DM;
    const float* W = a->in[WHICH == 0 ? I_WIN : WHICH == 1 ? I_WUP : I_WAO]; const unsigned* cmax = (const unsigned*)(a->ws + WS_CTL) + (WHICH == 0 ? CW_CMAX : WHICH == 1 ? CW_CMAX2 : CW_CMAX3);
    signed char* W8 = (signed char*)(a->ws + (WHICH == 0 ? WS_W8 : WHICH == 1 ? WS_WUP8 : WS_WA8)); float* SB = (float*)(a->ws + (WHICH == 0 ? WS_SB : WHICH == 1 ? WS_SB2 : WS_SB3));
#define W8ROW(n_) (WHICH == 0 ? w8_row(n_) : WHICH == 1 ? (n_) - DFF : (n_))
    for (int it = vcu; it < 32 * NBN; it += G) {
        const int kb = it / NBN, nq = it % NBN, nb = WHICH == 0 ? (nq < 16 ? nq : nq + 32) : WHICH == 1 ? nq + 43 : nq;
        const int n = nb * 256 + 4 * lane;
        const float* src = W + (size_t)(kb * 128 + wave * 16) * N + n;
        f32x4 v[16];
#pragma unroll
        for (int j = 0; j < 16; ++j) v[j] = __builtin_nontemporal_load((const f32x4*)(src + (size_t)j * N));
        f32x4 inv;
#pragma unroll
        for (int i = 0; i < 4; ++i) { const float m = __uint_as_float(cmax[W8ROW(n + i)]); inv[i] = m > 0.f ? 127.f / m : 0.f; }
        __syncthreads();
#pragma unroll
        for (int i = 0; i < 4; ++i) { u32x4 w;
#pragma unroll
            for (int d = 0; d < 4; ++d) { unsigned x = 0;
#pragma unroll
                for (int e = 0; e < 4; ++e) { const int q = (int)rintf(v[4 * d + e][i] * inv[i]); x |= (unsigned)(q & 255) << (8 * e); }
                w[d] = x; }
            *(LAS u32x4*)(T + (4 * lane + i) * 144 + wave * 16) = w; }
        __syncthreads();
#pragma unroll
        for (int q = 0; q < 4; ++q) { const int idx = q * 512 + tid, row = idx >> 3, ch = idx & 7;
            const u32x4 w = *(const LAS u32x4*)(T + row * 144 + ch * 16);
            *(u32x4*)(W8 + (size_t)W8ROW(nb * 256 + row) * 4096 + kb * 128 + ch * 16) = w; }
        if (kb == 0 && tid < 256) { const float m = __uint_as_float(cmax[W8ROW(nb * 256 + tid)]); SB[W8ROW(nb * 256 + tid)] = m > 0.f ? m * (1.f / 127.f) : 1.f; }
    }
    __syncthreads();
#undef W8ROW
}
__device__ __forceinline__ void p1_h1(KA a, unsigned char* lds_g, int vcu, int G, int wave, int lane, int tid) {
    LAS float* L = (LAS float*)lds_g;
    const int nrb = (MTOT + G - 1) / G, base = vcu * nrb, lim = (base + nrb) < MTOT ? (base + nrb) : MTOT;
    if (base < MTOT) {
        const int setLo = set_of(base); { const int vi[2] = {1, 0}; fill_mod_lds<2>(a, L, setLo, set_of(lim - 1), vi, tid); }
        f32x4 xa[8][2], xb[8][2];
        int row = base + wave;
        if (row < lim) LOADX(xa, row);
        for (; row < lim; row += 2 * NWAVES) {
            const int r2 = row + NWAVES, r3 = row + 2 * NWAVES;
            if (r2 < lim) LOADX(xb, r2);
            p1_row(a, xa, row, L, setLo, lane);
            if (r3 < lim) LOADX(xa, r3);
            if (r2 < lim) p1_row(a, xb, r2, L, setLo, lane);
        }
    }
    p1_w8<0>(a, vcu, G, wave, lane, tid, (LAS unsigned char*)lds_g + 65536);
    p1_w8<1>(a, vcu, G, wave, lane, tid, (LAS unsigned char*)lds_g + 65536);
    p1_w8<2>(a, vcu, G, wave, lane, tid, (LAS unsigned char*)lds_g + 65536);
}
__device__ __forceinline__ void p6_row(KA a, const u32x4 (&yp)[8], f32x4 (&x)[8][2], int row, const LAS float* L, int setLo, int lane) {
    const float rstd = rsqrtf(wave_sum(ssq_y(yp)) * (1.f / DM) + EPS);
    const LAS float* Lb = L + (set_of(row) == setLo ? 0 : 3 * 4096) + 8 * lane; float* orow = a->out + (size_t)row * DM + 8 * lane; bf16* hrow = (bf16*)(a->ws + WS_H) + (size_t)row * DM + 8 * lane;
    float ss1 = 0.f;
#pragma unroll
    for (int j = 0; j < 8; ++j) { float y[8]; unpack8(yp[j], y);
#pragma unroll
        for (int h = 0; h < 2; ++h) { const int c = 512 * j + 4 * h; const f32x4 yv = (f32x4){y[4 * h], y[4 * h + 1], y[4 * h + 2], y[4 * h + 3]};
            const f32x4 x1 = x[j][h] + *(const LAS f32x4*)(Lb + c) * (yv * rstd);
            *(f32x4*)(orow + c) = x1; x[j][h] = x1; ss1 += (x1[0] * x1[0] + x1[1] * x1[1]) + (x1[2] * x1[2] + x1[3] * x1[3]); }
        asm volatile("" ::: "memory"); }
    const float rstd1 = rsqrtf(wave_sum(ss1) * (1.f / DM) + EPS);
    float amax = 0.f;
#pragma unroll
    for (int j = 0; j < 8; ++j) {
#pragma unroll
        for (int h = 0; h < 2; ++h) { const int c = 512 * j + 4 * h; x[j][h] = (x[j][h] * rstd1) * *(const LAS f32x4*)(Lb + 4096 + c) + *(const LAS f32x4*)(Lb + 2 * 4096 + c);
            const f32x4 ab = __builtin_elementwise_abs(x[j][h]); amax = fmaxf(amax, fmaxf(fmaxf(ab[0], ab[1]), fmaxf(ab[2], ab[3]))); }
        *(u32x4*)(hrow + 512 * j) = pg8::pack8(x[j][0], x[j][1]); asm volatile("" ::: "memory"); }
#pragma unroll
    for (int o = 1; o < 64; o <<= 1) amax = fmaxf(amax, __shfl_xor(amax, o));
    const float sa = amax > 0.f ? amax * (1.f / 127.f) : 1.f, inv = 1.f / sa;
    if (lane == 0) ((float*)(a->ws + WS_SA))[row] = sa;
    signed char* qrow = (signed char*)(a->ws + WS_H8) + (size_t)row * DM + 8 * lane;
#pragma unroll
    for (int j = 0; j < 8; ++j) { unsigned w[2];
#pragma unroll
        for (int h = 0; h < 2; ++h) { const f32x4 q = x[j][h] * inv;
            const int q0 = (int)rintf(q[0]), q1 = (int)rintf(q[1]), q2 = (int)rintf(q[2]), q3 = (int)rintf(q[3]);
            w[h] = (unsigned)(q0 & 255) | ((unsigned)(q1 & 255) << 8) | ((unsigned)(q2 & 255) << 16) | ((unsigned)(q3 & 255) << 24); }
        u32x2 pw; pw.x = w[0]; pw.y = w[1]; *(u32x2*)(qrow + 512 * j) = pw; }
}
__device__ __forceinline__ void p6_x1_h2(KA a, unsigned char* lds_g, int vcu, int G, int wave, int lane, int tid) {
    LAS float* L = (LAS float*)lds_g; const bf16* Y = (const bf16*)(a->ws + WS_PROJ);
    const int nrb = (MTOT + G - 1) / G, base = vcu * nrb, lim = (base + nrb) < MTOT ? (base + nrb) : MTOT;
    if (base >= MTOT) return;
    const int setLo = set_of(base); { const int vi[3] = {2, 4, 3}; fill_mod_lds<3>(a, L, setLo, set_of(lim - 1), vi, tid); }
    u32x4 ya[8], yb[8]; f32x4 xa[8][2], xb[8][2];
    const int lane0 = lane;
    for (int row = base + wave; row < lim; row += 2 * NWAVES) {
        const int r2 = row + NWAVES;
        int lane = lane0; asm volatile("" : "+v"(lane));
        LOADY(ya, Y, row); LOADX(xa, row);
        if (r2 < lim) { LOADY(yb, Y, r2); LOADX(xb, r2); }
        p6_row(a, ya, xa, row, L, setLo, lane);
        if (r2 < lim) p6_row(a, yb, xb, r2, L, setLo, lane);
    }
}
#undef LOADX
#undef LOADY
#undef LOADO
constexpr int NR = 2;
__device__ __forceinline__ const float* mod_row(KA a, int row) { return (const float*)(a->ws + WS_MOD) + (size_t)set_of(row) * 24576; }
__device__ __forceinline__ void p10_final(KA a, int gw, int NGW, int lane, const bool dry) {
    const bf16* Fb = (const bf16*)(a->ws + WS_H);
    for (int row0 = gw; row0 < MTOT; row0 += NR * NGW) {
        int row[NR]; bool ok[NR]; u32x4 yp[NR][8]; f32x4 x[NR][8][2]; float rstd[NR];
#pragma unroll
        for (int i = 0; i < NR; ++i) { const int r = row0 + i * NGW; ok[i] = r < MTOT; row[i] = ok[i] ? r : row0;
            const bf16* frow = Fb + (size_t)row[i] * DM + 8 * lane; const float* orow = a->out + (size_t)row[i] * DM + 8 * lane;
#pragma unroll
            for (int j = 0; j < 8; ++j) yp[i][j] = *(const u32x4*)(frow + 512 * j);
#pragma unroll
            for (int j = 0; j < 8; ++j) { x[i][j][0] = *(const f32x4*)(orow + 512 * j); x[i][j][1] = *(const f32x4*)(orow + 512 * j + 4); } }
#pragma unroll
        for (int i = 0; i < NR; ++i) { float ss = 0.f;
#pragma unroll
            for (int j = 0; j < 8; ++j) { float y[8]; unpack8(yp[i][j], y);
#pragma unroll
                for (int e = 0; e < 8; ++e) ss += y[e] * y[e]; }
            rstd[i] = rsqrtf(wave_sum(ss) * (1.f / DM) + EPS); }
#pragma unroll
        for (int i = 0; i < NR; ++i) { const float* md = mod_row(a, row[i]) + 5 * DM + 8 * lane;
            float* orow = (dry ? (float*)(a->ws + WS_F) : a->out) + (size_t)row[i] * DM + 8 * lane;
#pragma unroll
            for (int j = 0; j < 8; ++j) { float y[8]; unpack8(yp[i][j], y);
#pragma unroll
                for (int h = 0; h < 2; ++h) { const int c = 512 * j + 4 * h; const f32x4 m5 = *(const f32x4*)(md + c);
                    const f32x4 yv = (f32x4){y[4 * h], y[4 * h + 1], y[4 * h + 2], y[4 * h + 3]};
                    if (ok[i]) *(f32x4*)(orow + c) = x[i][j][h] + m5 * (yv * rstd[i]); } }
        }
    }
}
__device__ __forceinline__ void p3_sconv(KA a, int gw, int NGW, int lane, const bool dry) {
    bf16* P = (bf16*)(a->ws + WS_PROJ); const float* w = a->in[I_WSCONV];
    for (int it = gw; it < (MTOT / 8) * 4; it += NGW) {
        const int r0 = (it >> 2) * 8, ch0 = (it & 3) * 512 + 8 * lane;
        const int L = r0 < NCTX ? 256 : 2048, t0 = r0 < NCTX ? (r0 & 255) : ((r0 - NCTX) & 2047);
        bf16* base = P + (size_t)r0 * INW + ch0;
        u32x4 cc[10], ch[10], cb[8];
        const u32x4 z = (u32x4){0u, 0u, 0u, 0u};
        if (t0 > 0) { cc[0] = *(const u32x4*)(base - INW + C_CC); ch[0] = *(const u32x4*)(base - INW + C_CH); } else { cc[0] = z; ch[0] = z; }
#pragma unroll
        for (int i = 0; i < 8; ++i) { cc[i + 1] = *(const u32x4*)(base + (size_t)i * INW + C_CC); ch[i + 1] = *(const u32x4*)(base + (size_t)i * INW + C_CH); cb[i] = *(const u32x4*)(base + (size_t)i * INW + C_CB); }
        if (t0 + 8 < L) { cc[9] = *(const u32x4*)(base + (size_t)8 * INW + C_CC); ch[9] = *(const u32x4*)(base + (size_t)8 * INW + C_CH); } else { cc[9] = z; ch[9] = z; }
        float w0[8], w1[8], w2[8];
#pragma unroll
        for (int e = 0; e < 8; ++e) { w0[e] = w[ch0 + e]; w1[e] = w[CONVD + ch0 + e]; w2[e] = w[2 * CONVD + ch0 + e]; }
        float prev[8], cur[8], nxt[8], t1[8], t2[8];
        unpack8(cc[0], t1); unpack8(ch[0], t2);
#pragma unroll
        for (int e = 0; e < 8; ++e) prev[e] = t1[e] * t2[e];
        unpack8(cc[1], t1); unpack8(ch[1], t2);
#pragma unroll
        for (int e = 0; e < 8; ++e) cur[e] = t1[e] * t2[e];
#pragma unroll
        for (int i = 0; i < 8; ++i) {
            unpack8(cc[i + 2], t1); unpack8(ch[i + 2], t2);
#pragma unroll
            for (int e = 0; e < 8; ++e) nxt[e] = t1[e] * t2[e];
            float cbf[8], o[8]; unpack8(cb[i], cbf);
#pragma unroll
            for (int e = 0; e < 8; ++e) { o[e] = cbf[e] * (w0[e] * prev[e] + w1[e] * cur[e] + w2[e] * nxt[e]); prev[e] = cur[e]; cur[e] = nxt[e]; }
            if (dry) *(u32x4*)((bf16*)(a->ws + WS_H) + (size_t)(r0 + i) * DM + ch0) = pack8f(o); else *(u32x4*)(base + (size_t)i * INW + C_CB) = pack8f(o);
        }
    }
}
__device__ __forceinline__ void p4_quant_a(KA a, int gw, int NGW, int lane) {
    const bf16* P = (const bf16*)(a->ws + WS_PROJ); signed char* A8 = (signed char*)(a->ws + WS_H8); float* SA = (float*)(a->ws + WS_SA);
    for (int row0 = gw; row0 < MTOT; row0 += 2 * NGW) {
        u32x4 v[2][8]; int row[2]; bool ok[2];
#pragma unroll
        for (int i = 0; i < 2; ++i) { const int r = row0 + i * NGW; ok[i] = r < MTOT; row[i] = ok[i] ? r : row0; const bf16* p = P + (size_t)row[i] * INW + C_Q + 8 * lane;
#pragma unroll
            for (int j = 0; j < 8; ++j) v[i][j] = *(const u32x4*)(p + 512 * j); }
#pragma unroll
        for (int i = 0; i < 2; ++i) { float amax = 0.f;
#pragma unroll
            for (int j = 0; j < 8; ++j) { float f[8]; unpack8(v[i][j], f);
#pragma unroll
                for (int e = 0; e < 8; ++e) amax = fmaxf(amax, fabsf(f[e])); }
#pragma unroll
            for (int o = 1; o < 64; o <<= 1) amax = fmaxf(amax, __shfl_xor(amax, o));
            const float sa = amax > 0.f ? amax * (1.f / 127.f) : 1.f, inv = 1.f / sa;
            if (ok[i]) { if (lane == 0) SA[row[i]] = sa;
#pragma unroll
                for (int j = 0; j < 8; ++j) { float f[8]; unpack8(v[i][j], f); unsigned w[2];
#pragma unroll
                    for (int h = 0; h < 2; ++h) { const int q0 = (int)rintf(f[4 * h] * inv), q1 = (int)rintf(f[4 * h + 1] * inv), q2 = (int)rintf(f[4 * h + 2] * inv), q3 = (int)rintf(f[4 * h + 3] * inv);
                        w[h] = (unsigned)(q0 & 255) | ((unsigned)(q1 & 255) << 8) | ((unsigned)(q2 & 255) << 16) | ((unsigned)(q3 & 255) << 24); }
                    u32x2 pw; pw.x = w[0]; pw.y = w[1]; *(u32x2*)(A8 + (size_t)row[i] * DM + 512 * j + 8 * lane) = pw; } }
        }
    }
}
__device__ __forceinline__ void p8_fixup(KA a, int gtid, int NGT) {
    bf16* Fb = (bf16*)(a->ws + WS_F); const float* w = a->in[I_WFCONV]; const float* sbg = (const float*)(a->ws + WS_SBG); const bf16* VAL = (const bf16*)(a->ws + WS_VAL);
    constexpr int NC4 = DFF / 4;
    for (int i = gtid; i < 56 * NC4; i += NGT) {
        const int sidx = i / NC4, c = (i % NC4) * 4; const int T = 32 + (sidx / 7) * 8 + (sidx % 7);
        const f32x4 gA254 = *(const f32x4*)(sbg + ((size_t)T * 4 + 2) * DFF + c), gA255 = *(const f32x4*)(sbg + ((size_t)T * 4 + 3) * DFF + c);
        const f32x4 gB0 = *(const f32x4*)(sbg + ((size_t)(T + 1) * 4 + 0) * DFF + c), gB1 = *(const f32x4*)(sbg + ((size_t)(T + 1) * 4 + 1) * DFF + c);
        const u32x2 pA = *(const u32x2*)(VAL + ((size_t)T * 256 + 255) * DFF + c), pB = *(const u32x2*)(VAL + ((size_t)(T + 1) * 256) * DFF + c);
        const f32x4 vA = (f32x4){pg8::bf_lo(pA.x), pg8::bf_hi(pA.x), pg8::bf_lo(pA.y), pg8::bf_hi(pA.y)}, vB = (f32x4){pg8::bf_lo(pB.x), pg8::bf_hi(pB.x), pg8::bf_lo(pB.y), pg8::bf_hi(pB.y)};
        const f32x4 w0 = *(const f32x4*)(w + c), w1 = *(const f32x4*)(w + DFF + c), w2 = *(const f32x4*)(w + 2 * DFF + c);
        const f32x4 ca = w0 * gA254 + w1 * gA255 + w2 * gB0, cb = w0 * gA255 + w1 * gB0 + w2 * gB1;
        f32x4 oa, ob;
#pragma unroll
        for (int j = 0; j < 4; ++j) { oa[j] = ca[j] * __builtin_amdgcn_rcpf(1.f + __expf(-ca[j])) * vA[j]; ob[j] = cb[j] * __builtin_amdgcn_rcpf(1.f + __expf(-cb[j])) * vB[j]; }
        u32x2 pa, pb; pa.x = pk2(oa[0], oa[1]); pa.y = pk2(oa[2], oa[3]); pb.x = pk2(ob[0], ob[1]); pb.y = pk2(ob[2], ob[3]);
        *(u32x2*)(Fb + ((size_t)T * 256 + 255) * DFF + c) = pa; *(u32x2*)(Fb + ((size_t)(T + 1) * 256) * DFF + c) = pb;
    }
}
__device__ __forceinline__ void p3_attention(KA a, char* lds, int vcu, int G, int tid, const bool dry) {
    bf16* P = (bf16*)(a->ws + WS_PROJ); const bf16* CKb = (const bf16*)(a->ws + WS_CK); const bf16* CVb = (const bf16*)(a->ws + WS_CV); const float* sinkp = a->in[I_SINK];
    const int wid = tid >> 6, lane = tid & 63, r32 = lane & 31, hi = lane >> 5;
    const int perL = (2048 + G - 1) / G, perC = (1024 + G - 1) / G;
    for (int i = 0; i < perL + perC; ++i) {
        const bool lat = i < perL;
        const int id = lat ? vcu * perL + i : vcu * perC + (i - perL);
        if (id >= (lat ? 2048 : 1024)) continue;
        att::Src S; int rowbase, kvh, hp, qb;
        if (lat) { hp = id & 1; qb = (id >> 1) & 15; kvh = (id >> 5) & 7; const int b = id >> 8; rowbase = NCTX + b * 2048;
            const int kb_lo = qb > 0 ? qb - 1 : 0, kb_hi = qb < 15 ? qb + 1 : 15;
            S.nA = 8; S.KA = CKb + (size_t)b * PAST * KVW + kvh * 128; S.VA = CVb + (size_t)b * PAST * KVW + kvh * 128;
            S.nB = (kb_hi - kb_lo + 1) * 2; S.kpos0 = kb_lo * 128; S.masked = 1; }
        else { hp = id & 1; qb = (id >> 1) & 1; kvh = (id >> 2) & 7; const int b = id >> 5; rowbase = b * 256;
            S.nA = 0; S.KA = CKb; S.VA = CVb; S.nB = 4; S.kpos0 = 0; S.masked = 0; }
        S.qpos0 = qb * 128;
        S.KB = P + (size_t)(rowbase + S.kpos0) * INW + C_K + kvh * 128; S.VB = P + (size_t)(rowbase + S.kpos0) * INW + C_V + kvh * 128;
        const int head = kvh * 4 + hp * 2 + (wid >> 2);
        const size_t qrow0 = (size_t)rowbase + qb * 128 + 32 * (wid & 3);
        bf16* Ow = dry ? (bf16*)(a->ws + WS_H) + qrow0 * DM + head * 128 : P + qrow0 * INW + C_Q + head * 128;
        att::attn_unit(P + (qrow0 + r32) * INW + C_Q + head * 128 + hi * 8, Ow, S, sinkp[head], lds, tid, dry ? DM : INW);
    }
}

__global__ void __launch_bounds__(NWAVES * 64, 2) mk_fwd(Args args_) {
    const KA kp = (KA)__builtin_amdgcn_kernarg_segment_ptr(); (void)args_;
#define args (launder(kp))
    extern __shared__ __attribute__((aligned(16))) unsigned char lds[];
    const int wave = __builtin_amdgcn_readfirstlane((int)threadIdx.x >> 6);
#define LANE_TID() const int lane = lane_id(); const int tid = wave * 64 + lane; (void)tid; (void)lane
    const int G = gridDim.x; const int bx = blockIdx.x; const int vcu = (G % 8 == 0) ? (bx % 8) * (G / 8) + bx / 8 : bx;
    const int gw = vcu * NWAVES + wave, NGW = G * NWAVES;
    LAS unsigned char* ldsl = (LAS unsigned char*)lds;
    volatile LAS unsigned* MISC = (volatile LAS unsigned*)(ldsl + MISC_OFF);
    { LANE_TID(); for (int u = tid; u < (LDS_BYTES - RING_BYTES) / 4; u += NWAVES * 64) ((LAS unsigned*)(ldsl + RING_BYTES))[u] = 0u; }
    __syncthreads();
    unsigned* ctl = (unsigned*)(args->ws + WS_CTL);
    XcdBarrier bar; bar.bar = ctl + CW_BAR; bar.x = 0; bar.st = nullptr;
    if (N_LAUNCHES == 1) { LANE_TID(); bar = xcd_barrier_post(ctl + CW_BAR, MISC + 8, tid); }
    const int lo = args->ph_lo, hi = args->ph_hi;
#ifndef PHASE_MASK
#define PHASE_MASK 0x7ff
#endif
#define IN(k) ((((PHASE_MASK) >> (k)) & 1) && lo <= (k) && (k) < hi)
#ifndef REPEAT_MASK
#define REPEAT_MASK 0
#endif
#ifndef PROBE_P0
#define PROBE_P0 0
#endif
#ifndef PROBE_DRY
#define PROBE_DRY 0
#endif
#define REPS(k) (1 + ((((REPEAT_MASK) | (PROBE_DRY)) >> (k)) & 1))
#define SEAM(k) do { if (IN(k) && IN((k) + 1)) { LANE_TID(); xcd_barrier(bar, tid); } } while (0)
#define Hb ((bf16*)(args->ws + WS_H))
#define Pb ((bf16*)(args->ws + WS_PROJ))
#define Fb ((bf16*)(args->ws + WS_F))

    if (IN(0)) for (int rep_ = 0; rep_ < REPS(0); ++rep_) { LANE_TID();
        for (int r2 = 0; r2 < 1 + (PROBE_P0 & 1); ++r2) p0_mod(args, lds, tid, G);
        for (int r2 = 0; r2 < 1 + (PROBE_P0 >> 1 & 1); ++r2) p0_convert(args, vcu, G, wave, lane, tid, gw * 64 + lane, NGW * 64, ldsl); }
    SEAM(0);
    if (IN(1)) for (int rep_ = 0; rep_ < REPS(1); ++rep_) { LANE_TID(); p1_h1(args, lds, vcu, G, wave, lane, tid); }
    SEAM(1);
    if (IN(2)) for (int rep_ = 0; rep_ < REPS(2); ++rep_) {
        LANE_TID();
        { pg8::Gemm g{Hb, (const bf16*)(args->ws + WS_WIN), MTOT, 8192, DM, DM, 1 << 30, 0}; pg8::GroupOrder S; S.init(MTOT, 8192, G, vcu); S.off0 = 16;
          pg8::EpiIn E{Pb, args->out + O_NK, args->out + O_NV, (const float*)(args->ws + WS_ROPE), (const float*)(args->ws + WS_ROPE) + 2048 * 64};
          pg8::gemm_phase<pg8::EpiIn, pg8::GroupOrder, true>(ldsl, g, S, E, tid); }
        { pg8::Gemm g{(const bf16*)(args->ws + WS_H8), (const bf16*)(args->ws + WS_W8), MTOT, 12288, DM, DM, 1 << 30, 0}; pg8::GroupOrder S; S.init(MTOT, 12288, G, vcu); S.split = 16; S.off0 = 0; S.off1 = 32;
          pg8::EpiIn8 E{Pb, (const float*)(args->ws + WS_SA), (const float*)(args->ws + WS_SB), (const float*)(args->ws + WS_ROPE), (const float*)(args->ws + WS_ROPE) + 2048 * 64};
          pg8::gemm_phase<pg8::EpiIn8, pg8::GroupOrder, true, true>(ldsl, g, S, E, tid); }
    }
    SEAM(2);
    if (IN(3)) for (int rep_ = 0; rep_ < REPS(3); ++rep_) { LANE_TID(); const bool dry = (PROBE_DRY >> 3 & 1) && rep_ == 0; p3_attention(args, (char*)lds, vcu, G, tid, dry); p3_sconv(args, gw, NGW, lane, dry); }
    SEAM(3);
    if (IN(4)) for (int rep_ = 0; rep_ < REPS(4); ++rep_) {
        LANE_TID();
        p4_quant_a(args, gw, NGW, lane);
        if (lo < hi - 1 || N_LAUNCHES == 1) xcd_barrier(bar, tid);
        { pg8::Gemm g{(const bf16*)(args->ws + WS_H8), (const bf16*)(args->ws + WS_WA8), MTOT, DM, DM, DM, 1 << 30, 0}; pg8::GroupOrder S; S.init(MTOT, DM, G, vcu);
          pg8::EpiT1 E{Pb, Hb, (const float*)(args->ws + WS_SA), (const float*)(args->ws + WS_SB3)};
          pg8::gemm_phase<pg8::EpiT1, pg8::GroupOrder, true, true>(ldsl, g, S, E, tid); }
        { pg8::Gemm g{Pb + C_CB, (const bf16*)(args->ws + WS_WCAT), MTOT, DM, CONVD, INW, 1 << 30, 0}; pg8::GroupOrder S; S.init(MTOT, DM, G, vcu);
          pg8::EpiMerge2 E{Pb, Hb};
          pg8::gemm_phase<pg8::EpiMerge2, pg8::GroupOrder, true>(ldsl, g, S, E, tid); }
    }
    SEAM(4);
    if (IN(5)) for (int rep_ = 0; rep_ < REPS(5); ++rep_) {
        pg8::Gemm g{Hb, (const bf16*)(args->ws + WS_WMIX), MTOT, DM, DM, DM, 1 << 30, 0}; LANE_TID(); pg8::GroupOrder S; S.init(MTOT, DM, G, vcu);
        pg8::EpiStore E{Pb, DM};
        pg8::gemm_phase<pg8::EpiStore, pg8::GroupOrder, true>(ldsl, g, S, E, tid);
    }
    SEAM(5);
    if (IN(6)) for (int rep_ = 0; rep_ < REPS(6); ++rep_) { LANE_TID(); p6_x1_h2(args, lds, vcu, G, wave, lane, tid); }
    SEAM(6);
    if (IN(7)) for (int rep_ = 0; rep_ < REPS(7); ++rep_) {
        LANE_TID();
        { pg8::Gemm g{(const bf16*)(args->ws + WS_H8), (const bf16*)(args->ws + WS_WUP8), MTOT, DFF, DM, DM, 1 << 30, 0}; pg8::GroupOrder S; S.init(MTOT, DFF, G, vcu);
          pg8::EpiVal E{(bf16*)(args->ws + WS_VAL), (const float*)(args->ws + WS_SA), (const float*)(args->ws + WS_SB2)};
          pg8::gemm_phase<pg8::EpiVal, pg8::GroupOrder, true, true>(ldsl, g, S, E, tid); }
        if (lo < hi - 1 || N_LAUNCHES == 1) xcd_barrier(bar, tid);
        { pg8::Gemm g{Hb, (const bf16*)(args->ws + WS_WUP), MTOT, DFF, DM, DM, 1 << 30, 0}; pg8::GroupOrder S; S.init(MTOT, DFF, G, vcu);
          pg8::EpiUp E{Fb, (const bf16*)(args->ws + WS_VAL), args->in[I_WFCONV], (float*)(args->ws + WS_SBG), (LAS float*)(ldsl + RING_BYTES + 1024)};
          pg8::gemm_phase<pg8::EpiUp, pg8::GroupOrder, true>(ldsl, g, S, E, tid); }
    }
    SEAM(7);
    if (IN(8)) for (int rep_ = 0; rep_ < REPS(8); ++rep_) { LANE_TID(); p8_fixup(args, gw * 64 + lane, NGW * 64); }
    SEAM(8);
    if (IN(9)) for (int rep_ = 0; rep_ < REPS(9); ++rep_) {
        pg8::Gemm g{Fb, (const bf16*)(args->ws + WS_WDN), MTOT, DM, DFF, DFF, 1 << 30, 0}; LANE_TID(); pg8::GroupOrder S; S.init(MTOT, DM, G, vcu);
        pg8::EpiStore E{Hb, DM};
        pg8::gemm_phase<pg8::EpiStore, pg8::GroupOrder, true>(ldsl, g, S, E, tid);
    }
    SEAM(9);
    if (IN(10)) for (int rep_ = 0; rep_ < REPS(10); ++rep_) { LANE_TID(); const bool dry = (PROBE_DRY >> 10 & 1) && rep_ == 0; p10_final(args, gw, NGW, lane, dry); }
#undef IN
#undef SEAM
#undef Hb
#undef Pb
#undef Fb
#undef args
}

extern "C" void kernel_launch(void* const* d_in, const int* in_sizes, int n_in, void* d_out, int out_size, void* d_ws, size_t ws_size, hipStream_t stream) {
    static int grid = 0;
    if (grid == 0) {
        if (n_in != 21 || (size_t)out_size != O_END || ws_size < WS_END) { fprintf(stderr, "kernel_launch: shape mismatch (n_in %d out %d ws %zu; need ws >= %zu)\n", n_in, out_size, ws_size, (size_t)WS_END); grid = -1; return; }
        int dev = 0, cus = 0;
        if (hipGetDevice(&dev) != hipSuccess || hipDeviceGetAttribute(&cus, hipDeviceAttributeMultiprocessorCount, dev) != hipSuccess) { grid = -1; return; }
        if (hipFuncSetAttribute((const void*)mk_fwd, hipFuncAttributeMaxDynamicSharedMemorySize, LDS_BYTES) != hipSuccess) { fprintf(stderr, "kernel_launch: hipFuncSetAttribute failed\n"); grid = -1; return; }
        int per_cu = 0;
        if (hipOccupancyMaxActiveBlocksPerMultiprocessor(&per_cu, (const void*)mk_fwd, NWAVES * 64, LDS_BYTES) != hipSuccess || per_cu < 1) fprintf(stderr, "kernel_launch: occupancy query reports %d\n", per_cu);
        (void)hipGetLastError();
        grid = cus;
    }
    if (grid < 0) return;
    (void)hipMemsetAsync((char*)d_ws + WS_CTL, 0, CTL_ZERO_BYTES, stream);
    Args a{};
    for (int i = 0; i < 21; ++i) a.in[i] = (const float*)d_in[i];
    a.out = (float*)d_out; a.ws = (unsigned char*)d_ws;
    for (int li = 0; li < N_LAUNCHES; ++li) {
        a.ph_lo = (N_LAUNCHES == 1) ? 0 : li; a.ph_hi = (N_LAUNCHES == 1) ? N_PHASES : li + 1;
        hipLaunchKernelGGL(mk_fwd, dim3(grid), dim3(NWAVES * 64), LDS_BYTES, stream, a);
    }
}
```

Baseline: 9.718 ms.

## Fuse SwiGLU up-projection into single int8 GEMM with interleaved gate/value weights

The gate half of the FFN up-projection moves from bf16 to int8, and the gate and value weight rows are interleaved into one int8 matrix, 128 channels each per 256-wide tile. One GEMM then produces both, and the epilogue does the conv, SiLU and multiply without a VAL round trip through memory. The bf16 H write in the norm phase is dropped, and value boundary rows are saved to a new scratch buffer for the seam fixup. This removes one GEMM pass, the VAL write/read traffic and a grid barrier, at the cost of int8 quantisation error on the gate path.

```diff
diff --git a/kernel.hip b/kernel.hip
--- a/kernel.hip
+++ b/kernel.hip
@@ -235,81 +235,62 @@
     }
 };
 
-struct EpiVal {
+struct EpiUp {
     typedef i32x4 acc_t;
     static constexpr bool PERM = true, HAS_MID = false;
-    bf16_t* V; const float* sa; const float* sb;
+    bf16_t* F; const float* wconv; float* sbg; float* sbv; PG8_LAS float* halo; const float* sa; const float* sb;
     __device__ __forceinline__ void mid(i32x4 (&)[2][2][4][2], const Unit&, int, int, int, int) const {}
     __device__ __forceinline__ void operator()(const i32x4 (&acc)[2][2][4][2], const Unit& u, int wr, int wc, int fr_, int fq_) const {
         int fr = fr_, fq = fq_; asm volatile("" : "+v"(fr), "+v"(fq));
-        const int row0 = u.pm * BM + wr * 64 + fr, col0 = u.pn * BM + wc * 32 + 8 * fq;
-        f32x4 cb[2][2];
-#pragma unroll
-        for (int bj = 0; bj < 2; ++bj)
-#pragma unroll
-            for (int n = 0; n < 2; ++n) cb[bj][n] = *(const f32x4*)(sb + col0 + bj * HALF + 4 * n);
-#pragma unroll
-        for (int ai = 0; ai < 2; ++ai)
-#pragma unroll
-            for (int m = 0; m < 4; ++m) { const int row = row0 + ai * HALF + m * 16; const float ra = sa[row]; bf16_t* rowp = V + (size_t)row * DFF + col0;
-#pragma unroll
-                for (int bj = 0; bj < 2; ++bj) __builtin_nontemporal_store(pack8(__builtin_convertvector(acc[ai][bj][m][0], f32x4) * cb[bj][0] * ra, __builtin_convertvector(acc[ai][bj][m][1], f32x4) * cb[bj][1] * ra), (u32x4*)(rowp + bj * HALF)); }
-    }
-};
-struct EpiUp {
-    typedef f32x4 acc_t;
-    static constexpr bool PERM = true, HAS_MID = false;
-    bf16_t* F; const bf16_t* VAL; const float* wconv; float* sbg; PG8_LAS float* halo;
-    __device__ __forceinline__ void mid(f32x4 (&)[2][2][4][2], const Unit&, int, int, int, int) const {}
-    __device__ __forceinline__ void operator()(const f32x4 (&acc)[2][2][4][2], const Unit& u, int wr, int wc, int fr_, int fq_) const {
-        int fr = fr_, fq = fq_; asm volatile("" : "+v"(fr), "+v"(fq));
-        const int colh = wc * 32 + 8 * fq, ch0 = u.pn * 256 + colh;
+        const int colh = wc * 32 + 8 * fq, ch0 = u.pn * 128 + colh;
+        f32x4 g[2][4][2], v[2][4][2];
+        { f32x4 cg[2], cv[2];
+#pragma unroll
+          for (int n = 0; n < 2; ++n) { cg[n] = *(const f32x4*)(sb + u.pn * 256 + colh + 4 * n); cv[n] = *(const f32x4*)(sb + u.pn * 256 + HALF + colh + 4 * n); }
+#pragma unroll
+          for (int ai = 0; ai < 2; ++ai)
+#pragma unroll
+              for (int m = 0; m < 4; ++m) { const float ra = sa[u.pm * BM + ai * HALF + wr * 64 + m * 16 + fr];
+#pragma unroll
+                  for (int n = 0; n < 2; ++n) { g[ai][m][n] = __builtin_convertvector(acc[ai][0][m][n], f32x4) * cg[n] * ra; v[ai][m][n] = __builtin_convertvector(acc[ai][1][m][n], f32x4) * cv[n] * ra; } } }
 #pragma unroll
         for (int ai = 0; ai < 2; ++ai) { const int sp = 2 * ai + wr;
-#pragma unroll
-            for (int bj = 0; bj < 2; ++bj) {
-                if (fr == 0)  { *(PG8_LAS f32x4*)(halo + (0 * 4 + sp) * 256 + bj * HALF + colh) = acc[ai][bj][0][0]; *(PG8_LAS f32x4*)(halo + (0 * 4 + sp) * 256 + bj * HALF + colh + 4) = acc[ai][bj][0][1]; }
-                if (fr == 15) { *(PG8_LAS f32x4*)(halo + (1 * 4 + sp) * 256 + bj * HALF + colh) = acc[ai][bj][3][0]; *(PG8_LAS f32x4*)(halo + (1 * 4 + sp) * 256 + bj * HALF + colh + 4) = acc[ai][bj][3][1]; } } }
+            if (fr == 0)  { *(PG8_LAS f32x4*)(halo + (0 * 4 + sp) * 128 + colh) = g[ai][0][0]; *(PG8_LAS f32x4*)(halo + (0 * 4 + sp) * 128 + colh + 4) = g[ai][0][1]; }
+            if (fr == 15) { *(PG8_LAS f32x4*)(halo + (1 * 4 + sp) * 128 + colh) = g[ai][3][0]; *(PG8_LAS f32x4*)(halo + (1 * 4 + sp) * 128 + colh + 4) = g[ai][3][1]; } }
         asm volatile("s_waitcnt lgkmcnt(0)" ::: "memory"); __builtin_amdgcn_s_barrier(); asm volatile("" ::: "memory");
         if (u.pm >= 32) {
-#pragma unroll
-            for (int bj = 0; bj < 2; ++bj) {
-                if (wr == 0 && fr < 2) { float* p = sbg + ((size_t)u.pm * 4 + fr) * DFF + ch0 + bj * HALF; *(f32x4*)p = acc[0][bj][0][0]; *(f32x4*)(p + 4) = acc[0][bj][0][1]; }
-                if (wr == 1 && fr >= 14) { float* p = sbg + ((size_t)u.pm * 4 + 2 + (fr - 14)) * DFF + ch0 + bj * HALF; *(f32x4*)p = acc[1][bj][3][0]; *(f32x4*)(p + 4) = acc[1][bj][3][1]; } }
+            if (wr == 0 && fr < 2) { float* p = sbg + ((size_t)u.pm * 4 + fr) * DFF + ch0; *(f32x4*)p = g[0][0][0]; *(f32x4*)(p + 4) = g[0][0][1];
+                if (fr == 0) { float* q = sbv + ((size_t)u.pm * 2) * DFF + ch0; *(f32x4*)q = v[0][0][0]; *(f32x4*)(q + 4) = v[0][0][1]; } }
+            if (wr == 1 && fr >= 14) { float* p = sbg + ((size_t)u.pm * 4 + 2 + (fr - 14)) * DFF + ch0; *(f32x4*)p = g[1][3][0]; *(f32x4*)(p + 4) = g[1][3][1];
+                if (fr == 15) { float* q = sbv + ((size_t)u.pm * 2 + 1) * DFF + ch0; *(f32x4*)q = v[1][3][0]; *(f32x4*)(q + 4) = v[1][3][1]; } }
         }
+        f32x4 w0[2], w1[2], w2[2];
+#pragma unroll
+        for (int n = 0; n < 2; ++n) { w0[n] = *(const f32x4*)(wconv + ch0 + 4 * n); w1[n] = *(const f32x4*)(wconv + DFF + ch0 + 4 * n); w2[n] = *(const f32x4*)(wconv + 2 * DFF + ch0 + 4 * n); }
 #define DPP_F(oldv, srcv, ctrl) __builtin_bit_cast(float, __builtin_amdgcn_update_dpp(__builtin_bit_cast(int, (float)(oldv)), __builtin_bit_cast(int, (float)(srcv)), (ctrl), 0xf, 0xf, false))
 #pragma unroll
-        for (int bj = 0; bj < 2; ++bj) {
-            f32x4 w0[2], w1[2], w2[2];
-#pragma unroll
-            for (int n = 0; n < 2; ++n) { const float* wp = wconv + ch0 + bj * HALF + 4 * n; w0[n] = *(const f32x4*)wp; w1[n] = *(const f32x4*)(wp + DFF); w2[n] = *(const f32x4*)(wp + 2 * DFF); }
-#pragma unroll
-            for (int ai = 0; ai < 2; ++ai) { const int sp = 2 * ai + wr;
-                f32x4 hup[2], hdn[2];
-#pragma unroll
-                for (int n = 0; n < 2; ++n) {
-                    hup[n] = (sp > 0) ? *(const PG8_LAS f32x4*)(halo + (1 * 4 + sp - 1) * 256 + bj * HALF + colh + 4 * n) : (f32x4){0.f, 0.f, 0.f, 0.f};
-                    hdn[n] = (sp < 3) ? *(const PG8_LAS f32x4*)(halo + (0 * 4 + sp + 1) * 256 + bj * HALF + colh + 4 * n) : (f32x4){0.f, 0.f, 0.f, 0.f}; }
-#pragma unroll
-                for (int m = 0; m < 4; ++m) {
-                    const size_t off = (size_t)(u.pm * BM + ai * HALF + wr * 64 + m * 16 + fr) * DFF + ch0 + bj * HALF;
-                    const u32x4 vp = __builtin_nontemporal_load((const u32x4*)(VAL + off));
-                    f32x4 o[2];
-#pragma unroll
-                    for (int n = 0; n < 2; ++n)
-#pragma unroll
-                        for (int j = 0; j < 4; ++j) {
-                            const float g = acc[ai][bj][m][n][j];
-                            float ub, db;
-                            if (m > 0) ub = DPP_F(0.f, acc[ai][bj][m > 0 ? m - 1 : 0][n][j], 0x121); else ub = hup[n][j];
-                            if (m < 3) db = DPP_F(0.f, acc[ai][bj][m < 3 ? m + 1 : 3][n][j], 0x12f); else db = hdn[n][j];
-                            const float up = DPP_F(ub, g, 0x111), dn = DPP_F(db, g, 0x101);
-                            const float cv = w0[n][j] * up + w1[n][j] * g + w2[n][j] * dn;
-                            const unsigned vw = vp[2 * n + (j >> 1)]; const float vl = (j & 1) ? bf_hi(vw) : bf_lo(vw);
-                            o[n][j] = cv * __builtin_amdgcn_rcpf(1.f + __expf(-cv)) * vl;
-                        }
-                    __builtin_nontemporal_store(pack8(o[0], o[1]), (u32x4*)(F + off));
-                }
+        for (int ai = 0; ai < 2; ++ai) { const int sp = 2 * ai + wr;
+            f32x4 hup[2], hdn[2];
+#pragma unroll
+            for (int n = 0; n < 2; ++n) {
+                hup[n] = (sp > 0) ? *(const PG8_LAS f32x4*)(halo + (1 * 4 + sp - 1) * 128 + colh + 4 * n) : (f32x4){0.f, 0.f, 0.f, 0.f};
+                hdn[n] = (sp < 3) ? *(const PG8_LAS f32x4*)(halo + (0 * 4 + sp + 1) * 128 + colh + 4 * n) : (f32x4){0.f, 0.f, 0.f, 0.f}; }
+#pragma unroll
+            for (int m = 0; m < 4; ++m) {
+                f32x4 o[2];
+#pragma unroll
+                for (int n = 0; n < 2; ++n)
+#pragma unroll
+                    for (int j = 0; j < 4; ++j) {
+                        const float gg = g[ai][m][n][j];
+                        float ub, db;
+                        if (m > 0) ub = DPP_F(0.f, g[ai][m > 0 ? m - 1 : 0][n][j], 0x121); else ub = hup[n][j];
+                        if (m < 3) db = DPP_F(0.f, g[ai][m < 3 ? m + 1 : 3][n][j], 0x12f); else db = hdn[n][j];
+                        const float up = DPP_F(ub, gg, 0x111), dn = DPP_F(db, gg, 0x101);
+                        const float cv = w0[n][j] * up + w1[n][j] * gg + w2[n][j] * dn;
+                        o[n][j] = cv * __builtin_amdgcn_rcpf(1.f + __expf(-cv)) * v[ai][m][n][j];
+                    }
+                __builtin_nontemporal_store(pack8(o[0], o[1]), (u32x4*)(F + (size_t)(u.pm * BM + ai * HALF + wr * 64 + m * 16 + fr) * DFF + ch0));
             }
         }
 #undef DPP_F
@@ -585,7 +566,7 @@
 constexpr int NWAVES = 8;
 
 constexpr size_t MiB = 1u << 20;
-constexpr size_t WS_CTL = 0, CTL_ZERO_BYTES = 196608;
+constexpr size_t WS_CTL = 0, CTL_ZERO_BYTES = 262144;
 constexpr size_t WS_MOD = 1 * MiB;
 constexpr size_t WS_ROPE = 2 * MiB;
 constexpr size_t WS_CK = 4 * MiB, WS_CV = 12 * MiB;
@@ -593,27 +574,26 @@
 constexpr size_t WS_WA8 = 36 * MiB;
 constexpr size_t WS_SB3 = 52 * MiB;
 constexpr size_t WS_WMIX = 68 * MiB;
-constexpr size_t WS_WUP = 100 * MiB;
-constexpr size_t WS_WUP8 = 186 * MiB;
+constexpr size_t WS_WUP8 = 100 * MiB;
 constexpr size_t WS_SB2 = 229 * MiB;
 constexpr size_t WS_WDN = 272 * MiB;
 constexpr size_t WS_H = 358 * MiB;
 constexpr size_t WS_WIN = 550 * MiB;
 constexpr size_t WS_H8 = 614 * MiB;
 constexpr size_t WS_PROJ = 710 * MiB;
-constexpr size_t WS_VAL = WS_PROJ;
 constexpr size_t WS_F = 1226 * MiB;
 constexpr size_t WS_SBG = 1742 * MiB;
+constexpr size_t WS_SBV = 1760 * MiB;
 constexpr size_t WS_W8 = 1670 * MiB;
-constexpr size_t WS_SA = 1718 * MiB, WS_SB = WS_SA + 131072;
-constexpr size_t WS_END = 1760 * MiB;
-static_assert(WS_WCAT + (size_t)4096 * 2048 * 2 <= WS_WA8 && WS_WA8 + (size_t)4096 * 4096 <= WS_SB3 && WS_SB3 + 4096 * 4 <= WS_WMIX && WS_WMIX + (size_t)4096 * 4096 * 2 <= WS_WUP && WS_WUP + (size_t)DFF * 4096 * 2 <= WS_WUP8 && WS_WUP8 + (size_t)DFF * 4096 <= WS_SB2 && WS_SB2 + DFF * 4 <= WS_WDN &&
-              WS_WDN + (size_t)4096 * DFF * 2 <= WS_H && WS_H + (size_t)MTOT * DM * 2 <= WS_WIN && WS_WIN + (size_t)8192 * 4096 * 2 <= WS_H8 && WS_H8 + (size_t)MTOT * DM <= WS_PROJ && WS_W8 + (size_t)12288 * 4096 <= WS_SA && WS_SB + 12288 * 4 <= WS_SBG &&
-              WS_PROJ + (size_t)MTOT * INW * 2 <= WS_W8 && WS_VAL + (size_t)MTOT * DFF * 2 <= WS_F && WS_F + (size_t)MTOT * DFF * 2 <= WS_SBG && WS_SBG + (size_t)96 * 4 * DFF * 4 <= WS_END && WS_CV + 8 * MiB <= WS_WCAT, "d_ws map");
+constexpr size_t WS_SA = 53 * MiB, WS_SB = 54 * MiB;
+constexpr size_t WS_END = 1770 * MiB;
+static_assert(WS_WCAT + (size_t)4096 * 2048 * 2 <= WS_WA8 && WS_WA8 + (size_t)4096 * 4096 <= WS_SB3 && WS_SB3 + 4096 * 4 <= WS_WMIX && WS_WMIX + (size_t)4096 * 4096 * 2 <= WS_WUP8 && WS_WUP8 + (size_t)UPW * 4096 <= WS_SB2 && WS_SB2 + UPW * 4 <= WS_WDN &&
+              WS_WDN + (size_t)4096 * DFF * 2 <= WS_H && WS_H + (size_t)MTOT * DM * 2 <= WS_WIN && WS_WIN + (size_t)8192 * 4096 * 2 <= WS_H8 && WS_H8 + (size_t)MTOT * DM <= WS_PROJ && WS_W8 + (size_t)12288 * 4096 <= WS_SBG && WS_SB3 + 4096 * 4 <= WS_SA && WS_SB + 12288 * 4 <= WS_WMIX &&
+              WS_PROJ + (size_t)MTOT * INW * 2 <= WS_W8 && WS_F + (size_t)MTOT * DFF * 2 <= WS_SBG && WS_SBG + (size_t)96 * 4 * DFF * 4 <= WS_SBV && WS_SBV + (size_t)96 * 2 * DFF * 4 <= WS_END && WS_SA + MTOT * 4 <= WS_SB && WS_CV + 8 * MiB <= WS_WCAT, "d_ws map");
 constexpr int CW_BAR = 4096;
 constexpr int CW_CMAX = 16384;
 constexpr int CW_CMAX2 = CW_CMAX + 12288;
-constexpr int CW_CMAX3 = CW_CMAX2 + 11008;
+constexpr int CW_CMAX3 = CW_CMAX2 + 22016;
 static_assert((CW_BAR + 3456) <= CW_CMAX && (CW_CMAX3 + 4096) * 4 <= (int)CTL_ZERO_BYTES, "control words inside the per-call memset");
 constexpr size_t O_NK = (size_t)MTOT * DM, O_NV = O_NK + (size_t)NCTX * KVW, O_END = O_NV + (size_t)NCTX * KVW;
 
@@ -750,6 +730,7 @@
         return r - 4096; }
     return n;
 }
+__device__ __forceinline__ int wup8_row(int n) { const int isv = n >= DFF, ch = isv ? n - DFF : n; return (ch >> 7) * 256 + isv * 128 + (ch & 127); }
 __device__ __forceinline__ int w8_row(int n) {
     if (n < 4096) { const int d = n & 127; return (n & ~127) | ((d & 64) | ((d & 16) << 1) | ((d & 8) << 1) | ((d & 4) << 1) | ((d & 32) >> 3) | (d & 3)); }
     return n - 8192;
@@ -762,7 +743,7 @@
     else if ((r -= I_IN) < I_AO) { c.W = a->in[I_WAO]; c.N = 4096; c.dst = (bf16*)(a->ws + WS_WCAT); c.ldk = 2048; nbn = 16; c.rowmap = 3; }
     else if ((r -= I_AO) < I_CO) { c.W = a->in[I_WCO]; c.N = 4096; c.dst = (bf16*)(a->ws + WS_WCAT); c.ldk = 2048; nbn = 16; }
     else if ((r -= I_CO) < I_MX) { c.W = a->in[I_WMIX]; c.N = 4096; c.dst = (bf16*)(a->ws + WS_WMIX); c.ldk = 4096; nbn = 16; }
-    else if ((r -= I_MX) < I_UP) { c.W = a->in[I_WUP]; c.N = UPW; c.dst = (bf16*)(a->ws + WS_WUP); c.ldk = 4096; nbn = 86; c.rowmap = 2; }
+    else if ((r -= I_MX) < I_UP) { c.W = a->in[I_WUP]; c.N = UPW; c.dst = (bf16*)(a->ws + WS_WUP8); c.ldk = 4096; nbn = 86; c.rowmap = 2; }
     else { r -= I_UP; c.W = a->in[I_WDN]; c.N = 4096; c.dst = (bf16*)(a->ws + WS_WDN); c.ldk = DFF; nbn = 16; }
     c.kb = r / nbn; c.nb = r % nbn; return c;
 }
@@ -778,8 +759,8 @@
 #define CVT_AMAX(V, C, T) do { f32x4 _m = (f32x4){0.f, 0.f, 0.f, 0.f}; _Pragma("unroll") for (int j = 0; j < 8; ++j) _m = __builtin_elementwise_max(_m, __builtin_elementwise_abs(V[j])); \
         *(LAS f32x4*)((T) + wave * 1024 + lane * 16) = _m; __syncthreads(); \
         if (tid < 256) { float _x = 0.f; _Pragma("unroll") for (int w_ = 0; w_ < 8; ++w_) _x = fmaxf(_x, *(const LAS float*)((T) + w_ * 1024 + tid * 4)); \
-            atomicMax((unsigned*)(a->ws + WS_CTL) + ((C).rowmap == 1 ? CW_CMAX + w8_row((C).nb * 256 + tid) : (C).rowmap == 2 ? CW_CMAX2 + ((C).nb - 43) * 256 + tid : CW_CMAX3 + (C).nb * 256 + tid), __float_as_uint(_x)); } } while (0)
-#define CVT_ITEM(V, C, T) do { if (((C).rowmap == 1 && ((C).nb < 16 || (C).nb >= 48)) || ((C).rowmap == 2 && (C).nb >= 43) || (C).rowmap == 3) CVT_AMAX(V, C, T); else CVT_PUT(V, C, T); } while (0)
+            atomicMax((unsigned*)(a->ws + WS_CTL) + ((C).rowmap == 1 ? CW_CMAX + w8_row((C).nb * 256 + tid) : (C).rowmap == 2 ? CW_CMAX2 + wup8_row((C).nb * 256 + tid) : CW_CMAX3 + (C).nb * 256 + tid), __float_as_uint(_x)); } } while (0)
+#define CVT_ITEM(V, C, T) do { if (((C).rowmap == 1 && ((C).nb < 16 || (C).nb >= 48)) || (C).rowmap == 2 || (C).rowmap == 3) CVT_AMAX(V, C, T); else CVT_PUT(V, C, T); } while (0)
 __device__ __forceinline__ void p0_convert(KA a, int vcu, int G, int wave, int lane, int tid, int gtid, int NGT, LAS unsigned char* L) {
     constexpr int NIT = 64 * 80 + 64 * 16 + 32 * 16 + 64 * 16 + 64 * 86 + 172 * 16;
     { f32x4 va[8], vb[8]; CvtItem ca, cb; int it = vcu; LAS unsigned char* T0 = L; LAS unsigned char* T1 = L + 36864;
@@ -856,12 +837,12 @@
         u32x2 pw; pw.x = w[0]; pw.y = w[1]; *(u32x2*)(qrow + 512 * j) = pw; }
 }
 template <int WHICH> __device__ __forceinline__ void p1_w8(KA a, int vcu, int G, int wave, int lane, int tid, LAS unsigned char* T) {
-    constexpr int NBN = WHICH == 0 ? 48 : WHICH == 1 ? 43 : 16, N = WHICH == 0 ? INW : WHICH == 1 ? UPW : DM;
+    constexpr int NBN = WHICH == 0 ? 48 : WHICH == 1 ? 86 : 16, N = WHICH == 0 ? INW : WHICH == 1 ? UPW : DM;
     const float* W = a->in[WHICH == 0 ? I_WIN : WHICH == 1 ? I_WUP : I_WAO]; const unsigned* cmax = (const unsigned*)(a->ws + WS_CTL) + (WHICH == 0 ? CW_CMAX : WHICH == 1 ? CW_CMAX2 : CW_CMAX3);
     signed char* W8 = (signed char*)(a->ws + (WHICH == 0 ? WS_W8 : WHICH == 1 ? WS_WUP8 : WS_WA8)); float* SB = (float*)(a->ws + (WHICH == 0 ? WS_SB : WHICH == 1 ? WS_SB2 : WS_SB3));
-#define W8ROW(n_) (WHICH == 0 ? w8_row(n_) : WHICH == 1 ? (n_) - DFF : (n_))
+#define W8ROW(n_) (WHICH == 0 ? w8_row(n_) : WHICH == 1 ? wup8_row(n_) : (n_))
     for (int it = vcu; it < 32 * NBN; it += G) {
-        const int kb = it / NBN, nq = it % NBN, nb = WHICH == 0 ? (nq < 16 ? nq : nq + 32) : WHICH == 1 ? nq + 43 : nq;
+        const int kb = it / NBN, nq = it % NBN, nb = WHICH == 0 ? (nq < 16 ? nq : nq + 32) : nq;
         const int n = nb * 256 + 4 * lane;
         const float* src = W + (size_t)(kb * 128 + wave * 16) * N + n;
         f32x4 v[16];
@@ -927,7 +908,7 @@
 #pragma unroll
         for (int h = 0; h < 2; ++h) { const int c = 512 * j + 4 * h; x[j][h] = (x[j][h] * rstd1) * *(const LAS f32x4*)(Lb + 4096 + c) + *(const LAS f32x4*)(Lb + 2 * 4096 + c);
             const f32x4 ab = __builtin_elementwise_abs(x[j][h]); amax = fmaxf(amax, fmaxf(fmaxf(ab[0], ab[1]), fmaxf(ab[2], ab[3]))); }
-        *(u32x4*)(hrow + 512 * j) = pg8::pack8(x[j][0], x[j][1]); asm volatile("" ::: "memory"); }
+        asm volatile("" ::: "memory"); }
 #pragma unroll
     for (int o = 1; o < 64; o <<= 1) amax = fmaxf(amax, __shfl_xor(amax, o));
     const float sa = amax > 0.f ? amax * (1.f / 127.f) : 1.f, inv = 1.f / sa;
@@ -1054,14 +1035,13 @@
     }
 }
 __device__ __forceinline__ void p8_fixup(KA a, int gtid, int NGT) {
-    bf16* Fb = (bf16*)(a->ws + WS_F); const float* w = a->in[I_WFCONV]; const float* sbg = (const float*)(a->ws + WS_SBG); const bf16* VAL = (const bf16*)(a->ws + WS_VAL);
+    bf16* Fb = (bf16*)(a->ws + WS_F); const float* w = a->in[I_WFCONV]; const float* sbg = (const float*)(a->ws + WS_SBG); const float* sbv = (const float*)(a->ws + WS_SBV);
     constexpr int NC4 = DFF / 4;
     for (int i = gtid; i < 56 * NC4; i += NGT) {
         const int sidx = i / NC4, c = (i % NC4) * 4; const int T = 32 + (sidx / 7) * 8 + (sidx % 7);
         const f32x4 gA254 = *(const f32x4*)(sbg + ((size_t)T * 4 + 2) * DFF + c), gA255 = *(const f32x4*)(sbg + ((size_t)T * 4 + 3) * DFF + c);
         const f32x4 gB0 = *(const f32x4*)(sbg + ((size_t)(T + 1) * 4 + 0) * DFF + c), gB1 = *(const f32x4*)(sbg + ((size_t)(T + 1) * 4 + 1) * DFF + c);
-        const u32x2 pA = *(const u32x2*)(VAL + ((size_t)T * 256 + 255) * DFF + c), pB = *(const u32x2*)(VAL + ((size_t)(T + 1) * 256) * DFF + c);
-        const f32x4 vA = (f32x4){pg8::bf_lo(pA.x), pg8::bf_hi(pA.x), pg8::bf_lo(pA.y), pg8::bf_hi(pA.y)}, vB = (f32x4){pg8::bf_lo(pB.x), pg8::bf_hi(pB.x), pg8::bf_lo(pB.y), pg8::bf_hi(pB.y)};
+        const f32x4 vA = *(const f32x4*)(sbv + ((size_t)T * 2 + 1) * DFF + c), vB = *(const f32x4*)(sbv + ((size_t)(T + 1) * 2) * DFF + c);
         const f32x4 w0 = *(const f32x4*)(w + c), w1 = *(const f32x4*)(w + DFF + c), w2 = *(const f32x4*)(w + 2 * DFF + c);
         const f32x4 ca = w0 * gA254 + w1 * gA255 + w2 * gB0, cb = w0 * gA255 + w1 * gB0 + w2 * gB1;
         f32x4 oa, ob;
@@ -1170,13 +1150,9 @@
     SEAM(6);
     if (IN(7)) for (int rep_ = 0; rep_ < REPS(7); ++rep_) {
         LANE_TID();
-        { pg8::Gemm g{(const bf16*)(args->ws + WS_H8), (const bf16*)(args->ws + WS_WUP8), MTOT, DFF, DM, DM, 1 << 30, 0}; pg8::GroupOrder S; S.init(MTOT, DFF, G, vcu);
-          pg8::EpiVal E{(bf16*)(args->ws + WS_VAL), (const float*)(args->ws + WS_SA), (const float*)(args->ws + WS_SB2)};
-          pg8::gemm_phase<pg8::EpiVal, pg8::GroupOrder, true, true>(ldsl, g, S, E, tid); }
-        if (lo < hi - 1 || N_LAUNCHES == 1) xcd_barrier(bar, tid);
-        { pg8::Gemm g{Hb, (const bf16*)(args->ws + WS_WUP), MTOT, DFF, DM, DM, 1 << 30, 0}; pg8::GroupOrder S; S.init(MTOT, DFF, G, vcu);
-          pg8::EpiUp E{Fb, (const bf16*)(args->ws + WS_VAL), args->in[I_WFCONV], (float*)(args->ws + WS_SBG), (LAS float*)(ldsl + RING_BYTES + 1024)};
-          pg8::gemm_phase<pg8::EpiUp, pg8::GroupOrder, true>(ldsl, g, S, E, tid); }
+        pg8::Gemm g{(const bf16*)(args->ws + WS_H8), (const bf16*)(args->ws + WS_WUP8), MTOT, UPW, DM, DM, 1 << 30, 0}; pg8::GroupOrder S; S.init(MTOT, UPW, G, vcu);
+        pg8::EpiUp E{Fb, args->in[I_WFCONV], (float*)(args->ws + WS_SBG), (float*)(args->ws + WS_SBV), (LAS float*)(ldsl + RING_BYTES + 1024), (const float*)(args->ws + WS_SA), (const float*)(args->ws + WS_SB2)};
+        pg8::gemm_phase<pg8::EpiUp, pg8::GroupOrder, true, true>(ldsl, g, S, E, tid);
     }
     SEAM(7);
     if (IN(8)) for (int rep_ = 0; rep_ < REPS(8); ++rep_) { LANE_TID(); p8_fixup(args, gw * 64 + lane, NGW * 64); }
```

Measured after the change: 8.738 ms. 1.11x faster.
